# Performance work log

Hardware: AMD Instinct MI355X
Metric: run time of the kernel (lower is better)

Reference implementation:

```python
"""Chunk-causal hybrid streaming-encoder trunk, YOCO-style dual path.

Layers 0..N_A-1 (mixer A): causal width-4 depthwise conv + RG-LRU recurrence (Griffin recurrent block).
After the last A layer (including its channel mixer) one shared K/V is projected from the residual stream.
Layers N_A..DEPTH-1 (mixer B): differential attention (Diff-Transformer) over that shared K/V with a
block-causal chunk mask (CHUNK frames), NoPE, own query projection per layer.
Every layer: half-step SwiGLU -> token mixer -> half-step SwiGLU (macaron). Every sub-layer is
sandwich-RMSNormed (pre and post) and adaLN-modulated (shift, scale, gate) by the per-sequence vector c.

Inputs: x (BATCH, SEQ, D_MODEL) float32, c (BATCH, D_MODEL) float32, plus weights.
Output: (BATCH, SEQ, D_MODEL).
"""
import math
import jax, jax.numpy as jnp
from jax import lax

D_MODEL = 2048
BATCH = 2
SEQ = 4096
DEPTH = 2

CHUNK = 64
N_A = DEPTH // 2
N_B = DEPTH - N_A
N_SUB = 3
D_FF = 3 * D_MODEL
D_RNN = D_MODEL
LRU_BLOCK = 256
LRU_HEADS = D_RNN // LRU_BLOCK
CONV_WIDTH = 4
LRU_C = 8.0
N_HEADS = 8
HEAD_DIM = D_MODEL // (2 * N_HEADS)
V_DIM = 2 * HEAD_DIM
Q_BLOCK = 128
NORM_EPS = 1e-6


def rmsnorm(x, g):
    xf = x.astype(jnp.float32)
    y = xf * lax.rsqrt(jnp.mean(xf * xf, axis=-1, keepdims=True) + NORM_EPS)
    return (y * g.astype(jnp.float32)).astype(x.dtype)


def swiglu(h, w_in, w_out):
    g, u = jnp.split(h @ w_in, 2, axis=-1)
    return (jax.nn.silu(g) * u) @ w_out


def modulated_sublayer(x, fn, g_pre, g_post, mod_j, weight):
    shift = mod_j[:, None, 0]
    scale = mod_j[:, None, 1]
    gate = mod_j[:, None, 2]
    h = rmsnorm(x, g_pre) * (1.0 + scale) + shift
    return x + weight * gate * rmsnorm(fn(h), g_post)


def causal_depthwise_conv(x, w, b):
    S = x.shape[1]
    xp = jnp.pad(x, ((0, 0), (CONV_WIDTH - 1, 0), (0, 0)))
    y = b
    for k in range(CONV_WIDTH):
        y = y + xp[:, k:k + S] * w[k]
    return y


def rglru(x, w_a, b_a, w_x, b_x, lam):
    B, S, C = x.shape
    xb = x.reshape(B, S, LRU_HEADS, LRU_BLOCK)
    r = jax.nn.sigmoid(jnp.einsum('bshi,hij->bshj', xb, w_a).reshape(B, S, C) + b_a)
    i = jax.nn.sigmoid(jnp.einsum('bshi,hij->bshj', xb, w_x).reshape(B, S, C) + b_x)
    log_a = -LRU_C * r.astype(jnp.float32) * jax.nn.softplus(-lam.astype(jnp.float32))
    a = jnp.exp(log_a)
    u = jnp.sqrt(-jnp.expm1(2.0 * log_a)) * (i * x).astype(jnp.float32)

    def combine(left, right):
        a_l, h_l = left
        a_r, h_r = right
        return a_l * a_r, a_r * h_l + h_r

    _, h = lax.associative_scan(combine, (a, u), axis=1)
    return h.astype(x.dtype)


def recurrent_mixer(h, w_in, conv_w, conv_b, w_a, b_a, w_x, b_x, lam, w_out):
    y, xr = jnp.split(h @ w_in, 2, axis=-1)
    xr = causal_depthwise_conv(xr, conv_w, conv_b)
    xr = rglru(xr, w_a, b_a, w_x, b_x, lam)
    return (jax.nn.gelu(y) * xr) @ w_out


def shared_kv(x, c_act, g_kv, w_kv_mod, b_kv_mod, w_kv):
    B, S, _ = x.shape
    shift, scale = jnp.split(c_act @ w_kv_mod + b_kv_mod, 2, axis=-1)
    h = rmsnorm(x, g_kv) * (1.0 + scale[:, None]) + shift[:, None]
    k, v = jnp.split(h @ w_kv, 2, axis=-1)
    return (k.reshape(B, S, N_HEADS, 2, HEAD_DIM), v.reshape(B, S, N_HEADS, V_DIM))


def diff_attention(h, k, v, w_q, lam_qk, g_sub, w_o, lam_init):
    B, S, _ = h.shape
    q = (h @ w_q).reshape(B, S, N_HEADS, 2, HEAD_DIM)
    lq = lam_qk.astype(jnp.float32)
    lam = jnp.exp(jnp.sum(lq[0] * lq[1])) - jnp.exp(jnp.sum(lq[2] * lq[3])) + lam_init
    key_chunk = jnp.arange(S) // CHUNK
    scale = HEAD_DIM ** -0.5
    vf = v.astype(jnp.float32)

    def block(i):
        q0 = i * Q_BLOCK
        qb = lax.dynamic_slice_in_dim(q, q0, Q_BLOCK, axis=1)
        s = jnp.einsum('bqhcd,bkhcd->bhcqk', qb, k).astype(jnp.float32) * scale
        q_chunk = (q0 + jnp.arange(Q_BLOCK)) // CHUNK
        mask = key_chunk[None, :] <= q_chunk[:, None]
        p = jax.nn.softmax(jnp.where(mask, s, -jnp.inf), axis=-1)
        attn = p[:, :, 0] - lam * p[:, :, 1]
        return jnp.einsum('bhqk,bkhe->bqhe', attn, vf)

    o = lax.map(block, jnp.arange(S // Q_BLOCK))
    o = jnp.moveaxis(o, 0, 1).reshape(B, S, N_HEADS, V_DIM)
    o = rmsnorm(o, g_sub) * (1.0 - lam_init)
    return o.reshape(B, S, N_HEADS * V_DIM).astype(h.dtype) @ w_o


def setup_inputs(seed: int = 0) -> dict:
    key = jax.random.key(seed)
    ks = iter(jax.random.split(key, 32))
    f32 = jnp.float32
    D = D_MODEL

    def nrm(shape, std):
        return jax.random.normal(next(ks), shape, f32) * std

    u = jax.random.uniform(next(ks), (N_A, D_RNN), f32, 0.9, 0.999)
    a0 = u ** (1.0 / LRU_C)
    lru_lambda = jnp.log(a0) - jnp.log1p(-a0)
    return {
        'x': nrm((BATCH, SEQ, D), 1.0),
        'c': nrm((BATCH, D), 1.0),
        'w_mod': nrm((DEPTH, D, 3 * N_SUB * D), 0.5 * D ** -0.5),
        'b_mod': nrm((DEPTH, 3 * N_SUB * D), 0.02),
        'norm_gain': 1.0 + nrm((DEPTH, 2 * N_SUB, D), 0.02),
        'w_ffn_in': nrm((DEPTH, 2, D, 2 * D_FF), D ** -0.5),
        'w_ffn_out': nrm((DEPTH, 2, D_FF, D), D_FF ** -0.5),
        'lru_w_in': nrm((N_A, D, 2 * D_RNN), D ** -0.5),
        'lru_conv_w': nrm((N_A, CONV_WIDTH, D_RNN), CONV_WIDTH ** -0.5),
        'lru_conv_b': nrm((N_A, D_RNN), 0.02),
        'lru_w_a': nrm((N_A, LRU_HEADS, LRU_BLOCK, LRU_BLOCK), LRU_BLOCK ** -0.5),
        'lru_b_a': nrm((N_A, D_RNN), 0.02),
        'lru_w_x': nrm((N_A, LRU_HEADS, LRU_BLOCK, LRU_BLOCK), LRU_BLOCK ** -0.5),
        'lru_b_x': nrm((N_A, D_RNN), 0.02),
        'lru_lambda': lru_lambda,
        'lru_w_out': nrm((N_A, D_RNN, D), D_RNN ** -0.5),
        'kv_gain': 1.0 + nrm((D,), 0.02),
        'kv_w_mod': nrm((D, 2 * D), 0.5 * D ** -0.5),
        'kv_b_mod': nrm((2 * D,), 0.02),
        'w_kv': nrm((D, N_HEADS * 2 * HEAD_DIM + N_HEADS * V_DIM), D ** -0.5),
        'attn_w_q': nrm((N_B, D, N_HEADS * 2 * HEAD_DIM), D ** -0.5),
        'attn_lambda_qk': nrm((N_B, 4, HEAD_DIM), 0.1),
        'attn_sub_gain': 1.0 + nrm((N_B, V_DIM), 0.02),
        'attn_w_o': nrm((N_B, N_HEADS * V_DIM, D), (N_HEADS * V_DIM) ** -0.5),
    }


def reference(x, c, w_mod, b_mod, norm_gain, w_ffn_in, w_ffn_out,
              lru_w_in, lru_conv_w, lru_conv_b, lru_w_a, lru_b_a, lru_w_x, lru_b_x,
              lru_lambda, lru_w_out, kv_gain, kv_w_mod, kv_b_mod, w_kv,
              attn_w_q, attn_lambda_qk, attn_sub_gain, attn_w_o):
    B = x.shape[0]
    c_act = jax.nn.silu(c)
    k = None
    v = None
    for l in range(DEPTH):
        if l == N_A:
            k, v = shared_kv(x, c_act, kv_gain, kv_w_mod, kv_b_mod, w_kv)
        mod = (c_act @ w_mod[l] + b_mod[l]).reshape(B, N_SUB, 3, D_MODEL)
        g = norm_gain[l]
        x = modulated_sublayer(x, lambda h: swiglu(h, w_ffn_in[l, 0], w_ffn_out[l, 0]),
                               g[0], g[1], mod[:, 0], 0.5)
        if l < N_A:
            j = l
            mixer = lambda h: recurrent_mixer(h, lru_w_in[j], lru_conv_w[j], lru_conv_b[j],
                                              lru_w_a[j], lru_b_a[j], lru_w_x[j], lru_b_x[j],
                                              lru_lambda[j], lru_w_out[j])
        else:
            j = l - N_A
            lam_init = 0.8 - 0.6 * math.exp(-0.3 * l)
            mixer = lambda h: diff_attention(h, k, v, attn_w_q[j], attn_lambda_qk[j],
                                             attn_sub_gain[j], attn_w_o[j], lam_init)
        x = modulated_sublayer(x, mixer, g[2], g[3], mod[:, 1], 1.0)
        x = modulated_sublayer(x, lambda h: swiglu(h, w_ffn_in[l, 1], w_ffn_out[l, 1]),
                               g[4], g[5], mod[:, 2], 0.5)
    return x
```

## Files before the change

### kernel.hip

```cpp
#include <hip/hip_runtime.h>
#include <hip/hip_bf16.h>
#include <cstdio>
#include <cstdint>
#define MK_PER_PHASE 0
namespace pg8 {
#define PG8_LAS __attribute__((address_space(3)))
typedef unsigned short bf16_t;
typedef short bf16x8 __attribute__((ext_vector_type(8)));
typedef float f32x4 __attribute__((ext_vector_type(4)));
typedef float f32x2 __attribute__((ext_vector_type(2)));
typedef unsigned u32x4 __attribute__((ext_vector_type(4)));
constexpr int BM = 256, BK = 64, HALF = 128, HTB = HALF * BK * 2  , STAGE_BYTES = 8 * HTB, NXCD = 8, WGM = 8;

__host__ __device__ __forceinline__ int lds_byte(int r, int c) { const int st = (r >> 4) * 2 + (c >> 5), rr = r & 15, cc = c & 31, ob = rr * 64 + cc * 2; return st * 1024 + (ob ^ (((ob >> 9) & 1) << 5)); }
__host__ __device__ __forceinline__ void stage_rc(int b, int& R, int& C) { const int st = b / 1024, sb = b % 1024, swz = sb ^ (((sb >> 9) & 1) << 5); R = (st >> 1) * 16 + swz / 64; C = (st & 1) * 32 + (swz % 64) / 2; }
__host__ __device__ __forceinline__ int perm32(int rho) { const int n = rho >> 4, i = rho & 15; return 8 * (i >> 2) + 4 * n + (i & 3); }

struct Unit { int pm, pn; };
struct Gemm { const bf16_t* A; const bf16_t* Bt; int M, N, K, lda, agrp; };

struct StaticOrder {
    int nM, nN, nwg, G, c;
    __host__ __device__ void init(int M, int N, int G_, int c_) { nM = M / BM; nN = N / BM; nwg = nM * nN; G = G_; c = c_; }
    __host__ __device__ bool next(int i, Unit& u) const {
        const long L = (long)i * G + c; if (L >= nwg) return false;
        int wgid = (int)L; { const int q = nwg / NXCD, r = nwg % NXCD, xcd = wgid % NXCD, off = wgid / NXCD; wgid = (xcd < r ? xcd * (q + 1) : r * (q + 1) + (xcd - r) * q) + off; }
        const int nig = WGM * nN, gid = wgid / nig, fm = gid * WGM, gsz = (nM - fm) < WGM ? (nM - fm) : WGM;
        u.pm = fm + ((wgid % nig) % gsz); u.pn = (wgid % nig) / gsz; return true;
    }
    __device__ __forceinline__ void a_ready(const Unit&) const {}
    __device__ __forceinline__ void done(const Unit&) const {}
};

__device__ __forceinline__ unsigned cvt_pk_bf16(float lo, float hi) { unsigned r; asm volatile("v_cvt_pk_bf16_f32 %0, %1, %2" : "=v"(r) : "v"(lo), "v"(hi)); return r; }
__device__ __forceinline__ float bf_lo(unsigned w) { return __uint_as_float(w << 16); }
__device__ __forceinline__ float bf_hi(unsigned w) { return __uint_as_float(w & 0xffff0000u); }
__device__ __forceinline__ float sigmoidf_(float v) { return __builtin_amdgcn_rcpf(1.0f + __builtin_amdgcn_exp2f(-1.4426950408889634f * v)); }
__device__ __forceinline__ float siluf_(float v) { return v * sigmoidf_(v); }
__device__ __forceinline__ float gelu_tanh_(float v) { const float t = 1.5957691216057308f * (v + 0.044715f * v * v * v); return v * sigmoidf_(t); }

struct EpiF32 {
    static constexpr bool PERM = false, AFTER_DRAIN = false;
    float* C; int ldc;
    __device__ __forceinline__ void operator()(const f32x4 (&acc)[2][2][4][2], const Unit& u, int wr, int wc, int fr, int fq) const {
        const int row0 = u.pm * BM + wr * 64 + fr, col0 = u.pn * BM + wc * 32 + 4 * fq;
#pragma unroll
        for (int ai = 0; ai < 2; ++ai)
#pragma unroll
            for (int m = 0; m < 4; ++m) { float* rowp = C + (size_t)(row0 + ai * HALF + m * 16) * ldc + col0;
#pragma unroll
                for (int bj = 0; bj < 2; ++bj)
#pragma unroll
                    for (int n = 0; n < 2; ++n) *(f32x4*)(rowp + bj * HALF + n * 16) = acc[ai][bj][m][n]; }
    }
};
struct EpiBf16 {
    static constexpr bool PERM = true, AFTER_DRAIN = false;
    bf16_t* O; int ldc; int split_cols; size_t split_stride;
    __device__ __forceinline__ void operator()(const f32x4 (&acc)[2][2][4][2], const Unit& u, int wr, int wc, int fr, int fq) const {
        const int row0 = u.pm * BM + wr * 64 + fr; int colt = u.pn * BM; bf16_t* base = O;
        if (split_cols) { const int t = colt / split_cols; base += (size_t)t * split_stride; colt -= t * split_cols; }
        const int col0 = colt + wc * 32 + 8 * fq;
#pragma unroll
        for (int ai = 0; ai < 2; ++ai)
#pragma unroll
            for (int m = 0; m < 4; ++m) { bf16_t* rowp = base + (size_t)(row0 + ai * HALF + m * 16) * ldc + col0;
#pragma unroll
                for (int bj = 0; bj < 2; ++bj) { const f32x4 v0 = acc[ai][bj][m][0], v1 = acc[ai][bj][m][1];
                    u32x4 w; w.x = cvt_pk_bf16(v0[0], v0[1]); w.y = cvt_pk_bf16(v0[2], v0[3]); w.z = cvt_pk_bf16(v1[0], v1[1]); w.w = cvt_pk_bf16(v1[2], v1[3]);
                    *(u32x4*)(rowp + bj * HALF) = w; } }
    }
};
struct EpiSwiglu {
    static constexpr bool PERM = true, AFTER_DRAIN = false;
    bf16_t* O; int ldc;
    __device__ __forceinline__ void operator()(const f32x4 (&acc)[2][2][4][2], const Unit& u, int wr, int wc, int fr, int fq) const {
        const int row0 = u.pm * BM + wr * 64 + fr, col0 = u.pn * HALF + wc * 32 + 8 * fq;
#pragma unroll
        for (int ai = 0; ai < 2; ++ai)
#pragma unroll
            for (int m = 0; m < 4; ++m) { bf16_t* rowp = O + (size_t)(row0 + ai * HALF + m * 16) * ldc + col0;
                float o[8];
#pragma unroll
                for (int n = 0; n < 2; ++n)
#pragma unroll
                    for (int i = 0; i < 4; ++i) o[4 * n + i] = siluf_(acc[ai][0][m][n][i]) * acc[ai][1][m][n][i];
                u32x4 w; w.x = cvt_pk_bf16(o[0], o[1]); w.y = cvt_pk_bf16(o[2], o[3]); w.z = cvt_pk_bf16(o[4], o[5]); w.w = cvt_pk_bf16(o[6], o[7]);
                *(u32x4*)rowp = w; }
    }
};
struct EpiLruIn {
    static constexpr bool PERM = true, AFTER_DRAIN = false;
    bf16_t* O0; bf16_t* O1; int ldc; int nsplit;
    __device__ __forceinline__ void operator()(const f32x4 (&acc)[2][2][4][2], const Unit& u, int wr, int wc, int fr, int fq) const {
        const bool act = u.pn < nsplit; bf16_t* base = act ? O0 : O1;
        const int row0 = u.pm * BM + wr * 64 + fr, col0 = (act ? u.pn : u.pn - nsplit) * BM + wc * 32 + 8 * fq;
#pragma unroll
        for (int ai = 0; ai < 2; ++ai)
#pragma unroll
            for (int m = 0; m < 4; ++m) { bf16_t* rowp = base + (size_t)(row0 + ai * HALF + m * 16) * ldc + col0;
#pragma unroll
                for (int bj = 0; bj < 2; ++bj) { f32x4 v0 = acc[ai][bj][m][0], v1 = acc[ai][bj][m][1];
                    if (act) {
#pragma unroll
                        for (int i = 0; i < 4; ++i) { v0[i] = gelu_tanh_(v0[i]); v1[i] = gelu_tanh_(v1[i]); } }
                    u32x4 w; w.x = cvt_pk_bf16(v0[0], v0[1]); w.y = cvt_pk_bf16(v0[2], v0[3]); w.z = cvt_pk_bf16(v1[0], v1[1]); w.w = cvt_pk_bf16(v1[2], v1[3]);
                    *(u32x4*)(rowp + bj * HALF) = w; } }
    }
};
__device__ __forceinline__ float neg_expm1_(float z) {
    const float s = -z * (1.0f + z * (0.5f + z * (0.16666667f + z * (0.041666668f + z * (0.008333334f + z * 0.0013888889f)))));
    const float d = 1.0f - __builtin_amdgcn_exp2f(1.4426950408889634f * z);
    return z > -0.5f ? s : d;
}
struct EpiGates {
    static constexpr bool PERM = true, AFTER_DRAIN = false;
    const bf16_t* X; float* Aout; float* Uout; int ldc; const float* gc;
    __device__ __forceinline__ void operator()(const f32x4 (&acc)[2][2][4][2], const Unit& u, int wr, int wc, int fr, int fq) const {
        const int row0 = u.pm * BM + wr * 64 + fr, ch0 = (u.pn >> 1) * BM + (u.pn & 1) * HALF + wc * 32 + 8 * fq;
#pragma unroll
        for (int n = 0; n < 2; ++n) {
            const f32x4 ba = *(const f32x4*)(gc + ch0 + 4 * n), bx = *(const f32x4*)(gc + ldc + ch0 + 4 * n), sp8 = *(const f32x4*)(gc + 2 * ldc + ch0 + 4 * n);
#pragma unroll
            for (int ai = 0; ai < 2; ++ai)
#pragma unroll
                for (int m = 0; m < 4; ++m) { const size_t off = (size_t)(row0 + ai * HALF + m * 16) * ldc + ch0 + 4 * n;
                    const f32x2 xw = *(const f32x2*)(X + off);
                    const unsigned w0 = __float_as_uint(xw.x), w1 = __float_as_uint(xw.y);
                    const f32x4 xv = {bf_lo(w0), bf_hi(w0), bf_lo(w1), bf_hi(w1)};
                    f32x4 av, uv;
#pragma unroll
                    for (int e = 0; e < 4; ++e) { const float r = sigmoidf_(acc[ai][0][m][n][e] + ba[e]), ig = sigmoidf_(acc[ai][1][m][n][e] + bx[e]), la = -sp8[e] * r;
                        av[e] = __builtin_amdgcn_exp2f(1.4426950408889634f * la); uv[e] = __builtin_sqrtf(neg_expm1_(2.0f * la)) * (ig * xv[e]); }
                    *(f32x4*)(Aout + off) = av; *(f32x4*)(Uout + off) = uv; asm volatile("" ::: "memory"); }
        }
    }
};
template <class Epi, class Sched, bool ALIGN_EPI>
__device__ __forceinline__ void gemm_phase(PG8_LAS unsigned char* lds, const Gemm g, const Sched& S, const Epi& E) {
    int tid = threadIdx.x; asm volatile("" : "+v"(tid)); const int wid = __builtin_amdgcn_readfirstlane(tid >> 6), lane = tid & 63, wr = wid >> 2, wc = wid & 3, fr = lane & 15, fq = lane >> 4;
    const int K = g.K, nt = K / BK, lda = g.lda;
    unsigned voffA[2], voffB[2];
#pragma unroll
    for (int i = 0; i < 2; ++i) { int R, C; stage_rc(tid * 16 + i * 8192, R, C); const int Rb = Epi::PERM ? ((R & ~31) + perm32(R & 31)) : R;
        voffA[i] = (unsigned)(R * lda + C) * 2u; voffB[i] = (unsigned)(Rb * K + C) * 2u; }
    const size_t kstep = (size_t)(BK * 2);
    const size_t hstepA = (size_t)HALF * lda * 2, hstepB = (size_t)HALF * K * 2;
    const size_t tstepA = 2 * hstepA, tstepB = 2 * hstepB;
    const unsigned ldsw = (unsigned)wid * 1024u;
    const int aoff = lds_byte(wr * 64 + fr, fq * 8), boff = lds_byte(wc * 32 + fr, fq * 8);
#define PG8_SA(b, h) (((b) * 2 + (h)) * HTB)
#define PG8_SB(b, h) ((4 + (b) * 2 + (h)) * HTB)
#define PG8_STAGE(bufoff, gbase, voff) do { _Pragma("unroll") for (int _i = 0; _i < 2; ++_i) \
        __builtin_amdgcn_global_load_lds((const unsigned*)((const char*)(gbase) + (voff)[_i]), (PG8_LAS unsigned*)(lds + (bufoff) + ldsw + _i * 8192), 16, 0, 0); } while (0)
#define PG8_LDA(dst, b, h) do { _Pragma("unroll") for (int m = 0; m < 4; ++m) _Pragma("unroll") for (int k = 0; k < 2; ++k) dst[m][k] = *(const PG8_LAS bf16x8*)(lds + PG8_SA(b, h) + aoff + m * 2048 + k * 1024); } while (0)
#define PG8_LDB(dst, b, h) do { _Pragma("unroll") for (int n = 0; n < 2; ++n) _Pragma("unroll") for (int k = 0; k < 2; ++k) dst[n][k] = *(const PG8_LAS bf16x8*)(lds + PG8_SB(b, h) + boff + n * 2048 + k * 1024); } while (0)
#define PG8_MMA(ai, bj, At, Bt) do { __builtin_amdgcn_s_setprio(1); _Pragma("unroll") for (int m = 0; m < 4; ++m) _Pragma("unroll") for (int n = 0; n < 2; ++n) _Pragma("unroll") for (int k = 0; k < 2; ++k) \
        acc[ai][bj][m][n] = __builtin_amdgcn_mfma_f32_16x16x32_bf16(Bt[n][k], At[m][k], acc[ai][bj][m][n], 0, 0, 0); __builtin_amdgcn_s_setprio(0); } while (0)
#define PG8_WAIT_V(n) asm volatile("s_waitcnt vmcnt(" #n ")" ::: "memory")
#define PG8_WAIT_L(n) asm volatile("s_waitcnt lgkmcnt(" #n ")" ::: "memory")
#define PG8_BAR __builtin_amdgcn_s_barrier()
#define PG8_SCHED __builtin_amdgcn_sched_barrier(0)
#define PG8_APTR(u_) ((const char*)g.A + (size_t)(u_).pm * tstepA + (size_t)(((u_).pn >> 1) * g.agrp) * 2)
#define PG8_BPTR(u_) ((const char*)g.Bt + (size_t)(u_).pn * tstepB)
    Unit cur, nxt; int ui = 0;
    if (!S.next(0, cur)) return;
    f32x4 acc[2][2][4][2];
#pragma unroll
    for (int a = 0; a < 2; ++a)
#pragma unroll
        for (int b = 0; b < 2; ++b)
#pragma unroll
            for (int m = 0; m < 4; ++m)
#pragma unroll
                for (int n = 0; n < 2; ++n) acc[a][b][m][n] = (f32x4){0.f, 0.f, 0.f, 0.f};
    bf16x8 At[4][2], B0[2][2], B1[2][2];
    const char* cA = PG8_APTR(cur); const char* cB = PG8_BPTR(cur);
    S.a_ready(cur);
    PG8_STAGE(PG8_SB(0, 0), cB, voffB); PG8_STAGE(PG8_SB(0, 1), cB + hstepB, voffB); PG8_STAGE(PG8_SA(0, 0), cA, voffA); PG8_STAGE(PG8_SA(0, 1), cA + hstepA, voffA);
    if (wr == 1) PG8_BAR;
    PG8_WAIT_V(2); PG8_BAR;
    PG8_STAGE(PG8_SB(1, 0), cB + kstep, voffB); PG8_STAGE(PG8_SA(1, 0), cA + kstep, voffA); PG8_STAGE(PG8_SB(1, 1), cB + hstepB + kstep, voffB);
    PG8_WAIT_V(6); PG8_BAR;
    for (;;) {
        const bool has_next = S.next(ui + 1, nxt);
        const char* nA = has_next ? PG8_APTR(nxt) : cA; const char* nB = has_next ? PG8_BPTR(nxt) : cB;
        for (int t = 0; t < nt; t += 2) {
            const bool last = (t == nt - 2);
            const char* a1 = cA + (size_t)(t + 1) * kstep;
            const char* a2 = last ? nA : cA + (size_t)(t + 2) * kstep; const char* b2 = last ? nB : cB + (size_t)(t + 2) * kstep;
            const char* a3 = a2 + kstep; const char* b3 = b2 + kstep;
            if (last && has_next) S.a_ready(nxt);
            PG8_LDB(B0, 0, 0); PG8_LDB(B1, 0, 1); PG8_SCHED; PG8_LDA(At, 0, 0); PG8_STAGE(PG8_SA(1, 1), a1 + hstepA, voffA);
            PG8_WAIT_V(8); PG8_WAIT_L(0); PG8_BAR; PG8_MMA(0, 0, At, B0); PG8_MMA(0, 1, At, B1); PG8_BAR; PG8_SCHED;
            PG8_LDA(At, 0, 1); PG8_STAGE(PG8_SB(0, 0), b2, voffB); PG8_STAGE(PG8_SB(0, 1), b2 + hstepB, voffB); PG8_STAGE(PG8_SA(0, 0), a2, voffA);
            PG8_WAIT_V(8); PG8_WAIT_L(0); PG8_BAR; PG8_MMA(1, 0, At, B0); PG8_MMA(1, 1, At, B1); PG8_BAR; PG8_SCHED;
            PG8_LDB(B0, 1, 0); PG8_LDB(B1, 1, 1); PG8_SCHED; PG8_LDA(At, 1, 0); PG8_STAGE(PG8_SA(0, 1), a2 + hstepA, voffA);
            PG8_WAIT_V(8); PG8_WAIT_L(0); PG8_BAR; PG8_MMA(0, 0, At, B0); PG8_MMA(0, 1, At, B1); PG8_BAR; PG8_SCHED;
            PG8_LDA(At, 1, 1); PG8_STAGE(PG8_SB(1, 0), b3, voffB); PG8_STAGE(PG8_SB(1, 1), b3 + hstepB, voffB); PG8_STAGE(PG8_SA(1, 0), a3, voffA);
            PG8_WAIT_V(8); PG8_WAIT_L(0); PG8_BAR; PG8_MMA(1, 0, At, B0); PG8_MMA(1, 1, At, B1); PG8_BAR; PG8_SCHED;
        }
        if constexpr (ALIGN_EPI) { if (wr == 0) PG8_BAR; }
        E(acc, cur, wr, wc, fr, fq); S.done(cur);
        if (!has_next) break;
#pragma unroll
        for (int a = 0; a < 2; ++a)
#pragma unroll
            for (int b = 0; b < 2; ++b)
#pragma unroll
                for (int m = 0; m < 4; ++m)
#pragma unroll
                    for (int n = 0; n < 2; ++n) acc[a][b][m][n] = (f32x4){0.f, 0.f, 0.f, 0.f};
        cur = nxt; cA = nA; cB = nB; ++ui;
        if constexpr (ALIGN_EPI) { if (wr == 1) PG8_BAR; }
    }
    PG8_WAIT_V(0);
    if constexpr (!ALIGN_EPI) { if (wr == 0) PG8_BAR; }
    PG8_BAR;
#undef PG8_SA
#undef PG8_SB
#undef PG8_STAGE
#undef PG8_LDA
#undef PG8_LDB
#undef PG8_MMA
#undef PG8_WAIT_V
#undef PG8_WAIT_L
#undef PG8_BAR
#undef PG8_SCHED
#undef PG8_APTR
#undef PG8_BPTR
}
}
namespace attn {
using bf16 = __hip_bfloat16;
typedef short bf16x8 __attribute__((ext_vector_type(8)));
typedef short s16x4 __attribute__((ext_vector_type(4)));
typedef float f32x16 __attribute__((ext_vector_type(16)));
typedef float f32x4 __attribute__((ext_vector_type(4)));
typedef unsigned u32x4 __attribute__((ext_vector_type(4)));
template <class A, class Bt> struct same_t { static constexpr bool v = false; };
template <class A> struct same_t<A, A> { static constexpr bool v = true; };
constexpr int D = 128;
constexpr int QP = 2048, KVP = 2048, OP = 4096;
constexpr int CHUNKM1 = 63;
constexpr float THR = 8.f;
constexpr bool WSKIP = false;
constexpr float SCALE = 0.08838834764831845f;
constexpr int NW = 8, QBLK = 32, KVBLK = 64, QB = NW * QBLK;
constexpr int SHM_V = KVBLK * D * 2, SHM_K = KVBLK * D * 2;
constexpr int LDS_BYTES = 2 * SHM_V + 2 * SHM_K + NW * 64 * 4;
#define KSWZ(row, colB) ((row) * 256 + ((colB) ^ (((row) & 7) << 4)))
#define SBAR() __builtin_amdgcn_sched_barrier(0)
__device__ __forceinline__ int v_st(int k, int c) { const int kk = (k & ~0xC) | ((k & 4) << 1) | ((k & 8) >> 1); return ((kk >> 3) * 4 + (c >> 5)) * 512 + ((kk & 7) * 32 + (c & 31)) * 2; }
__device__ __forceinline__ int v_rd_base(int lane) { return ((lane & 3) << 3) | (((lane >> 2) & 3) << 6) | (((lane >> 4) & 1) << 5) | (((lane >> 5) & 1) << 8); }
constexpr int v_rd_off(int d0, int ks, int half) { return d0 * 512 + ks * 4096 + half * 2048; }
__device__ __forceinline__ int crow(int r, int hi) { return (r & 3) + 8 * (r >> 2) + 4 * hi; }
__device__ __forceinline__ unsigned cvtpk(float lo, float hi) {
    unsigned r; asm volatile("v_cvt_pk_bf16_f32 %0, %1, %2" : "=v"(r) : "v"(lo), "v"(hi)); return r;
}
__device__ __forceinline__ bf16x8 pack8(f32x4 a, f32x4 b) {
    u32x4 w = {cvtpk(a[0], a[1]), cvtpk(a[2], a[3]), cvtpk(b[0], b[1]), cvtpk(b[2], b[3])};
    return *reinterpret_cast<bf16x8*>(&w);
}
template <class T> __device__ __forceinline__ bf16x8 load8(const T* p) {
    if constexpr (same_t<T, float>::v) { return pack8(*(const f32x4*)p, *(const f32x4*)(p + 4)); }
    else { return *reinterpret_cast<const bf16x8*>(p); }
}
__device__ __forceinline__ void mask_tile(f32x16& p0, f32x16& p1, int dq, unsigned W) {
    const float NEG = -__builtin_inff();
#pragma unroll
    for (int r = 0; r < 16; ++r) {
        const int c = (r & 3) + 8 * (r >> 2);
        if ((unsigned)(dq - c) >= W) p0[r] = NEG;
        if ((unsigned)(dq - c - 32) >= W) p1[r] = NEG;
    }
}
__device__ __forceinline__ void partialSM(f32x16& p0, f32x16& p1, float& m_reg, float& mn, float& alpha) {
    float pmax = p0[0]; for (int r = 1; r < 16; ++r) pmax = fmaxf(pmax, p0[r]); for (int r = 0; r < 16; ++r) pmax = fmaxf(pmax, p1[r]);
    { auto rr = __builtin_amdgcn_permlane32_swap(__float_as_uint(pmax), __float_as_uint(pmax), false, false);
      pmax = fmaxf(__uint_as_float(rr[0]), __uint_as_float(rr[1])); }
    constexpr float C2 = 1.4426950408889634f * SCALE;
    if (__builtin_expect(__all((pmax - m_reg) * SCALE <= THR), 1)) { mn = m_reg; alpha = 1.f; }
    else { mn = fmaxf(m_reg, pmax); alpha = __builtin_amdgcn_exp2f((m_reg - mn) * C2); m_reg = mn; }
    const float mnL = -mn * C2;
    for (int r = 0; r < 16; ++r) p0[r] = fmaf(p0[r], C2, mnL); for (int r = 0; r < 16; ++r) p1[r] = fmaf(p1[r], C2, mnL);
    for (int r = 0; r < 16; ++r) p0[r] = __builtin_amdgcn_exp2f(p0[r]);
}
__device__ __forceinline__ void finishSM(f32x16& p0, f32x16& p1, float alpha, float& l_reg, bf16x8& pa0, bf16x8& pa1, bf16x8& pa2, bf16x8& pa3) {
    for (int r = 0; r < 16; ++r) p1[r] = __builtin_amdgcn_exp2f(p1[r]);
    float ps = 0; for (int r = 0; r < 16; ++r) ps += p0[r]; for (int r = 0; r < 16; ++r) ps += p1[r];
    { auto rr = __builtin_amdgcn_permlane32_swap(__float_as_uint(ps), __float_as_uint(ps), false, false);
      ps = __uint_as_float(rr[0]) + __uint_as_float(rr[1]); }
    l_reg = l_reg * alpha + ps;
#define PK4(P, B_, OUT) do { unsigned a0 = cvtpk(P[B_+0], P[B_+1]), a1 = cvtpk(P[B_+2], P[B_+3]);                          \
        unsigned b0 = cvtpk(P[B_+4], P[B_+5]), b1 = cvtpk(P[B_+6], P[B_+7]);                                             \
        auto r0 = __builtin_amdgcn_permlane32_swap(a0, b0, false, false); auto r1 = __builtin_amdgcn_permlane32_swap(a1, b1, false, false); \
        u32x4 w = {r0[0], r1[0], r0[1], r1[1]}; OUT = *reinterpret_cast<bf16x8*>(&w); } while (0)
    PK4(p0, 0, pa0); PK4(p0, 8, pa1); PK4(p1, 0, pa2); PK4(p1, 8, pa3);
#undef PK4
}
template <int KB, bool SK>
__device__ __forceinline__ void qkt(f32x16& p0, f32x16& p1, const char* K_lds, int r32, int hi, const bf16x8* qr, bool act) {
    if (SK && !act) { const float NEG = -__builtin_inff();
#pragma unroll
        for (int r = 0; r < 16; ++r) { p0[r] = NEG; p1[r] = NEG; } return; }
    p0 = f32x16{}; p1 = f32x16{};
    const char* kb[4];
#pragma unroll
    for (int dd = 0; dd < 4; ++dd) kb[dd] = K_lds + KB * SHM_K + KSWZ(r32, (dd * 16 + hi * 8) * 2);
#pragma unroll
    for (int d0 = 0; d0 < 8; ++d0) { const char* a = kb[d0 & 3] + (d0 >> 2) * 128;
        bf16x8 b0 = *reinterpret_cast<const bf16x8*>(a);
        bf16x8 b1 = *reinterpret_cast<const bf16x8*>(a + 32 * 256);
        p0 = __builtin_amdgcn_mfma_f32_32x32x16_bf16(b0, qr[d0], p0, 0, 0, 0);
        p1 = __builtin_amdgcn_mfma_f32_32x32x16_bf16(b1, qr[d0], p1, 0, 0, 0); }
}
template <int VB, bool SK>
__device__ __forceinline__ void pv_tile(f32x16* o, int vb0, bf16x8 pa0, bf16x8 pa1, bf16x8 pa2, bf16x8 pa3, bool act) {
    if (SK && !act) return;
#define TRRD(dst, off) asm volatile("ds_read_b64_tr_b16 %0, %1 offset:%2" : "=&v"(dst) : "v"(vb0), "i"(off) : "memory")
#define PV_D0(d0) do { s16x4 l0, l1, l2, l3, h0, h1, h2, h3; constexpr int b_ = VB * SHM_V + v_rd_off(d0, 0, 0);     \
        TRRD(l0, b_); TRRD(h0, b_ + 2048); TRRD(l1, b_ + 4096); TRRD(h1, b_ + 6144); TRRD(l2, b_ + 8192); TRRD(h2, b_ + 10240); TRRD(l3, b_ + 12288); TRRD(h3, b_ + 14336); \
        asm volatile("s_waitcnt lgkmcnt(0)" ::: "memory"); SBAR();                 \
        o[d0] = __builtin_amdgcn_mfma_f32_32x32x16_bf16(pa0, (bf16x8){l0[0], l0[1], l0[2], l0[3], h0[0], h0[1], h0[2], h0[3]}, o[d0], 0, 0, 0);   \
        o[d0] = __builtin_amdgcn_mfma_f32_32x32x16_bf16(pa1, (bf16x8){l1[0], l1[1], l1[2], l1[3], h1[0], h1[1], h1[2], h1[3]}, o[d0], 0, 0, 0);   \
        o[d0] = __builtin_amdgcn_mfma_f32_32x32x16_bf16(pa2, (bf16x8){l2[0], l2[1], l2[2], l2[3], h2[0], h2[1], h2[2], h2[3]}, o[d0], 0, 0, 0);   \
        o[d0] = __builtin_amdgcn_mfma_f32_32x32x16_bf16(pa3, (bf16x8){l3[0], l3[1], l3[2], l3[3], h3[0], h3[1], h3[2], h3[3]}, o[d0], 0, 0, 0); } while (0)
    PV_D0(0); PV_D0(1); PV_D0(2); PV_D0(3);
#undef PV_D0
#undef TRRD
}

template <class TIn, class TOut> struct BlockRef { const TIn* Q; const TIn* K; const TIn* V; TOut* O; int P0; };
template <class TIn> struct Seam {
    bf16x8 qr[8];
    bf16x8 st_v0, st_v1, st_k0, st_k1; f32x4 sf0, sf1, sf2, sf3;
    f32x4 tq[16];
};
__device__ __forceinline__ int swa_jlo(int P0, int W) { const int lowk = P0 - W + 1; return lowk > 0 ? lowk / KVBLK : 0; }
#define ROW(p, k0, rr) ((p) + (size_t)((k0) + (rr)) * KVP + sc)
#define VMW() asm volatile("s_waitcnt vmcnt(0)" ::: "memory")
#define VMWN(n) asm volatile("s_waitcnt vmcnt(%0)" :: "i"(n) : "memory")
#define SLOAD_H(Kp, Vp, k0) do { S.st_v0 = load8<TIn>(ROW(Vp, k0, sr)); S.st_v1 = load8<TIn>(ROW(Vp, k0, 32 + sr));              \
                         S.st_k0 = load8<TIn>(ROW(Kp, k0, sr)); S.st_k1 = load8<TIn>(ROW(Kp, k0, 32 + sr)); } while (0)
#define SWRITE_HK(bf) do { *(bf16x8*)(K_lds + (bf) * SHM_K + kws) = S.st_k0; *(bf16x8*)(K_lds + (bf) * SHM_K + kws + 32 * 256) = S.st_k1; } while (0)
#define SWRITE_HV(bf) do { *(bf16x8*)(V_lds + (bf) * SHM_V + vst0) = S.st_v0; *(bf16x8*)(V_lds + (bf) * SHM_V + vst1) = S.st_v1; } while (0)
#define SWRITE_H(bf) do { SWRITE_HV(bf); SWRITE_HK(bf); } while (0)
#define SLOAD_F(p, k0) do { S.sf0 = *(const f32x4*)ROW(p, k0, sr); S.sf1 = *(const f32x4*)(ROW(p, k0, sr) + 4);                \
                            S.sf2 = *(const f32x4*)ROW(p, k0, 32 + sr); S.sf3 = *(const f32x4*)(ROW(p, k0, 32 + sr) + 4); } while (0)
#define SWRITE_KF(bf) do { *(bf16x8*)(K_lds + (bf) * SHM_K + kws) = pack8(S.sf0, S.sf1); *(bf16x8*)(K_lds + (bf) * SHM_K + kws + 32 * 256) = pack8(S.sf2, S.sf3); } while (0)
#define SWRITE_VF(bf) do { *(bf16x8*)(V_lds + (bf) * SHM_V + vst0) = pack8(S.sf0, S.sf1); *(bf16x8*)(V_lds + (bf) * SHM_V + vst1) = pack8(S.sf2, S.sf3); } while (0)
template <class TIn, class TOut>
__device__ __forceinline__ void causal_swa_prime(const BlockRef<TIn, TOut>& cur, int W, char* lds, Seam<TIn>& S) {
    constexpr bool F32 = same_t<TIn, float>::v;
    int tid = threadIdx.x; asm volatile("" : "+v"(tid)); const int wid = __builtin_amdgcn_readfirstlane(tid >> 6), lane = tid & 63, r32 = lane & 31, hi = lane >> 5;
    const int sr = tid >> 4, sc = (tid & 15) * 8, kws = KSWZ(sr, sc * 2); char* K_lds = lds + 2 * SHM_V;
    const int kb0 = swa_jlo(cur.P0, W) * KVBLK;
    for (int d0 = 0; d0 < 8; ++d0) S.qr[d0] = load8<TIn>(cur.Q + (size_t)(wid * QBLK + r32) * QP + d0 * 16 + hi * 8);
    if constexpr (F32) { SLOAD_F((const float*)cur.K, kb0); VMW(); SWRITE_KF(0); SBAR(); SLOAD_F((const float*)cur.V, kb0); }
    else { SLOAD_H(cur.K, cur.V, kb0); VMW(); SWRITE_HK(0); }
    __syncthreads();
}
template <class TIn, class TOut>
__device__ __forceinline__ void causal_swa_block(const BlockRef<TIn, TOut>& cur, const BlockRef<TIn, TOut>& nxt, int skv, int W, char* lds, Seam<TIn>& S) {
    constexpr bool F32 = same_t<TIn, float>::v;
    int tid = threadIdx.x; asm volatile("" : "+v"(tid)); const int wid = __builtin_amdgcn_readfirstlane(tid >> 6), lane = tid & 63, r32 = lane & 31, hi = lane >> 5;
    const int j_lo = swa_jlo(cur.P0, W);
    int j_hi = (cur.P0 + QB - 1) / KVBLK + 1; if (j_hi > skv / KVBLK) j_hi = skv / KVBLK;
    const int NT = j_hi - j_lo;
    const int kbn = swa_jlo(nxt.P0, W) * KVBLK;
    const int qlo = (cur.P0 + wid * QBLK) | (CHUNKM1), qm = qlo - 4 * hi;
    char* V_lds = lds; char* K_lds = lds + 2 * SHM_V;
    float* ws = (float*)(lds + 2 * SHM_V + 2 * SHM_K) + wid * 64; float* li_l = ws, * al_l = ws + 32;
    float m_reg = -1e30f, l_reg = 0; f32x16 o[4] = {};
    const int sr = tid >> 4, sc = (tid & 15) * 8, vst0 = v_st(sr, sc), vst1 = v_st(32 + sr, sc), kws = KSWZ(sr, sc * 2);
    const int vb0 = (int)(uintptr_t)V_lds + v_rd_base(lane);
    const TIn* Kh = cur.K; const TIn* Vh = cur.V;
#define RESC(a) do { if (__any((a) < 1.f)) { if (hi == 0) al_l[r32] = (a); asm volatile("s_waitcnt lgkmcnt(0)" ::: "memory");              \
                     for (int d_ = 0; d_ < 4; ++d_) for (int r = 0; r < 16; ++r) o[d_][r] *= al_l[crow(r, hi)]; } } while (0)
#define KBASE(t) ((j_lo + (t)) * KVBLK)
#define ACT(t) (KBASE(t) <= qlo + QBLK - 1 && KBASE(t) + KVBLK - 1 >= qlo - W + 1)
#define MASKT(P0_, P1_, t) do { const int kb_ = KBASE(t); if ((!SK || ACT(t)) && (kb_ + KVBLK - 1 > qlo || kb_ <= qlo + QBLK - 1 - W)) mask_tile(P0_, P1_, qm - kb_, (unsigned)W); } while (0)
    constexpr int NQL = F32 ? 16 : 8;
    constexpr bool SK = WSKIP && !F32;
#define SEAM_K0() do { VMWN(NQL); if constexpr (F32) { SWRITE_KF(0); SBAR(); SLOAD_F((const float*)nxt.V, kbn); } else { SWRITE_HK(0); } SBAR(); } while (0)
    f32x16 pA0, pA1, pB0, pB1; float mnA, mnB, alA, alB; bf16x8 pa0, pa1, pa2, pa3;
    if constexpr (F32) { VMW(); SWRITE_VF(0); SBAR(); } else { SWRITE_HV(0); SBAR(); }
    if (NT > 1) { if constexpr (F32) SLOAD_F((const float*)Kh, KBASE(1)); else SLOAD_H(Kh, Vh, KBASE(1)); }
    SBAR(); qkt<0, SK>(pA0, pA1, K_lds, r32, hi, S.qr, ACT(0));
    if constexpr (F32) { if (NT > 1) { VMW(); SWRITE_KF(1); SBAR(); SLOAD_F((const float*)Vh, KBASE(1)); } }
    MASKT(pA0, pA1, 0); partialSM(pA0, pA1, m_reg, mnA, alA);
    if (NT > 1) { VMW(); if constexpr (F32) { SWRITE_VF(1); SBAR(); if (NT > 2) SLOAD_F((const float*)Kh, KBASE(2)); } else SWRITE_H(1); }
    __syncthreads();
#define HALF_STEP(PX0, PX1, mnX, alX, PY0, PY1, alY, t, KB, VB, SB) do {                                                      \
        SBAR(); qkt<KB, SK>(PX0, PX1, K_lds, r32, hi, S.qr, ACT(t));                                             \
        finishSM(PY0, PY1, alY, l_reg, pa0, pa1, pa2, pa3); SBAR();                                                           \
        if ((t) + 1 < NT) { if constexpr (F32) { VMW(); SWRITE_KF(SB); SBAR(); SLOAD_F((const float*)Vh, KBASE((t) + 1)); }  \
                            else { SLOAD_H(Kh, Vh, KBASE((t) + 1)); } SBAR(); }                                               \
        pv_tile<VB, SK>(o, vb0, pa0, pa1, pa2, pa3, ACT((t) - 1)); MASKT(PX0, PX1, (t)); partialSM(PX0, PX1, m_reg, mnX, alX);                                        \
        __syncthreads();                                                                                                      \
        if ((t) + 1 < NT) { VMW(); if constexpr (F32) { SWRITE_VF(SB); SBAR(); if ((t) + 2 < NT) SLOAD_F((const float*)Kh, KBASE((t) + 2)); } \
                            else { SWRITE_H(SB); } }                                                                          \
        RESC(alX); __syncthreads(); } while (0)
    for (int t = 1; t + 1 < NT; t += 2) {
        HALF_STEP(pB0, pB1, mnB, alB, pA0, pA1, alA, t, 1, 0, 0);
        HALF_STEP(pA0, pA1, mnA, alA, pB0, pB1, alB, t + 1, 0, 1, 1);
    }
    const bool even = (NT & 1) == 0;
    if (even) { SBAR(); qkt<1, SK>(pB0, pB1, K_lds, r32, hi, S.qr, ACT(NT - 1)); SBAR(); }
#define QROW(e) (nxt.Q + (size_t)(wid * QBLK + r32) * QP + ((e) >> 1) * 16 + hi * 8 + ((e) & 1) * 4)
    if constexpr (F32) { SLOAD_F((const float*)nxt.K, kbn); SBAR();
#pragma unroll
        for (int e = 0; e < 8; ++e) S.tq[e] = *(const f32x4*)QROW(e); }
    else { SLOAD_H(nxt.K, nxt.V, kbn); SBAR();
#pragma unroll
        for (int d0 = 0; d0 < 8; ++d0) S.qr[d0] = load8<TIn>(nxt.Q + (size_t)(wid * QBLK + r32) * QP + d0 * 16 + hi * 8); }
    SBAR();
    finishSM(pA0, pA1, alA, l_reg, pa0, pa1, pa2, pa3); SBAR();
    if constexpr (F32) {
#pragma unroll
        for (int e = 8; e < 16; ++e) S.tq[e] = *(const f32x4*)QROW(e); SBAR(); }
#undef QROW
    pv_tile<0, SK>(o, vb0, pa0, pa1, pa2, pa3, ACT(even ? NT - 2 : NT - 1));
    if (even) { MASKT(pB0, pB1, NT - 1); partialSM(pB0, pB1, m_reg, mnB, alB); __syncthreads(); RESC(alB);
        finishSM(pB0, pB1, alB, l_reg, pa0, pa1, pa2, pa3); SBAR(); pv_tile<1, SK>(o, vb0, pa0, pa1, pa2, pa3, ACT(NT - 1)); }
    SBAR(); SEAM_K0();
    if (hi == 0) li_l[r32] = l_reg; asm volatile("s_waitcnt lgkmcnt(0)" ::: "memory");
    float rli[16];
#pragma unroll
    for (int r = 0; r < 16; ++r) rli[r] = __builtin_amdgcn_rcpf(li_l[crow(r, hi)]);
    TOut* Ow = cur.O + (size_t)(wid * QBLK) * OP;
#pragma unroll
    for (int r = 0; r < 16; ++r) { const int orow = crow(r, hi);
#pragma unroll
        for (int d0 = 0; d0 < 4; ++d0) { const float v = o[d0][r] * rli[r];
            if constexpr (same_t<TOut, float>::v) { Ow[(size_t)orow * OP + d0 * 32 + r32] = v; }
            else { const float vn = __shfl_xor(v, 1);
                   if ((r32 & 1) == 0) *(unsigned*)(Ow + (size_t)orow * OP + d0 * 32 + r32) = cvtpk(v, vn); } } }
    if constexpr (F32) {
#pragma unroll
        for (int d0 = 0; d0 < 8; ++d0) S.qr[d0] = pack8(S.tq[2 * d0], S.tq[2 * d0 + 1]); }
    __syncthreads();
#undef RESC
#undef KBASE
#undef ACT
#undef MASKT
#undef SEAM_K0
#undef HALF_STEP
}
#undef ROW
#undef VMW
#undef VMWN
#undef SLOAD_H
#undef SWRITE_HK
#undef SWRITE_HV
#undef SWRITE_H
#undef SLOAD_F
#undef SWRITE_KF
#undef SWRITE_VF
}
constexpr int NWAVES = 8;
constexpr int NPH = 27;
#ifndef MK_PER_PHASE
#define MK_PER_PHASE 0
#endif
#ifndef MK_STOP_AFTER
#define MK_STOP_AFTER (NPH - 1)
#endif

constexpr int BATCH = 2, SEQ = 4096, DM = 2048, M = BATCH * SEQ, DFF = 6144, NMOD = 18432, NMODT = 2 * NMOD + 4096;
constexpr int NH = 8, VD = 256, LRUB = 256;
constexpr float NORM_EPS = 1e-6f;
constexpr float LAM_INIT = 0.35550906759096315f;

constexpr size_t MiB = 1u << 20;
constexpr size_t WS_CTL = 0, CTL_ZERO_BYTES = 1 * MiB;
constexpr size_t WS_MODP = 2 * MiB, WS_MOD = 8 * MiB, WS_AGP = 9 * MiB, WS_AGH = 11 * MiB, WS_SAGP = 13 * MiB, WS_SAGH = 14 * MiB, WS_GC = 15 * MiB;
constexpr size_t WS_WG = 16 * MiB, WS_WLIN = 18 * MiB, WS_WLOUT = 34 * MiB, WS_WKV = 42 * MiB, WS_WQ = 58 * MiB, WS_WO = 66 * MiB;
constexpr size_t WS_WFIN = 74 * MiB, WS_WFOUT = 266 * MiB;
constexpr size_t WS_XS = 362 * MiB, WS_Y = 426 * MiB, WS_H = 490 * MiB, WS_HKV = 522 * MiB, WS_ACT = 554 * MiB;
constexpr size_t WS_YG = 650 * MiB, WS_XR = 682 * MiB, WS_XRC = 714 * MiB, WS_A = 746 * MiB, WS_U = 810 * MiB, WS_HG = 874 * MiB;
constexpr size_t WS_Q = 906 * MiB, WS_K = 938 * MiB, WS_V = 970 * MiB, WS_OC = 1002 * MiB, WS_ON = 1066 * MiB, WS_END = 1098 * MiB;
constexpr int CW_BAR = 4096;

constexpr int RING_OFF = 0, RING_BYTES = 131072;
constexpr int LDSCTL_OFF = RING_BYTES, MISC_OFF = LDSCTL_OFF + 320;
constexpr int LDS_BYTES = 147456;

#define GAS __attribute__((address_space(1)))
#define LAS __attribute__((address_space(3)))
typedef unsigned short bf16;
typedef unsigned v4u __attribute__((ext_vector_type(4)));
typedef unsigned v2u __attribute__((ext_vector_type(2)));
typedef float f32x4 __attribute__((ext_vector_type(4)));
#define LDS_WAIT() asm volatile("s_waitcnt lgkmcnt(0)" ::: "memory")
#define VM_WAIT() asm volatile("s_waitcnt vmcnt(0)" ::: "memory")
__device__ __forceinline__ unsigned f2bf(float f) { unsigned u = __builtin_bit_cast(unsigned, f); return (u + 0x7fffu + ((u >> 16) & 1u)) >> 16; }
__device__ __forceinline__ unsigned pk2(float lo, float hi) { return f2bf(lo) | (f2bf(hi) << 16); }
__device__ __forceinline__ float bflo(unsigned w) { return __uint_as_float(w << 16); }
__device__ __forceinline__ float bfhi(unsigned w) { return __uint_as_float(w & 0xffff0000u); }
__device__ __forceinline__ float wave_sum(float v) {
#pragma unroll
    for (int o = 1; o < 64; o <<= 1) v += __shfl_xor(v, o);
    return v;
}
__device__ __forceinline__ float silu_f(float v) { return v / (1.0f + __expf(-v)); }
#define XB_TMO      128
#define XB_XCNT(j)  (256  + 64 * (j))
#define XB_XSUB(j)  (1280 + 64 * (j))
#define XB_XGEN(j)  (2304 + 64 * (j))
#define XB_TOP      3328
#define XB_TOPGEN   3392
#define XCD_BAR_WORDS 3456
#define XB_SPIN_CAP (1u << 18)

__device__ __forceinline__ unsigned xb_ld(unsigned* p)              { return __hip_atomic_load(p, __ATOMIC_RELAXED, __HIP_MEMORY_SCOPE_AGENT); }
__device__ __forceinline__ unsigned xb_add(unsigned* p, unsigned v) { return __hip_atomic_fetch_add(p, v, __ATOMIC_RELAXED, __HIP_MEMORY_SCOPE_AGENT); }
__device__ __forceinline__ unsigned xb_xcc_id() { return (unsigned)__builtin_amdgcn_s_getreg((3 << 11) | 20) & 0xFu; }
#define XB_SPIN(cond, bar) do { unsigned _sp = 0; while (cond) { __builtin_amdgcn_s_sleep(1); \
    if ((++_sp & 255u) == 0u) { if (xb_ld(&(bar)[XB_TMO])) break; if (_sp > XB_SPIN_CAP) { atomicAdd(&(bar)[XB_TMO], 1u); break; } } } } while (0)

struct XcdBarrier {
    unsigned* bar; unsigned x;
    volatile LAS unsigned* st;
};

__device__ __forceinline__ XcdBarrier xcd_barrier_post(unsigned* bar, volatile LAS unsigned* st) {
    XcdBarrier b; b.bar = bar; b.x = xb_xcc_id(); b.st = st;
    if (threadIdx.x == 0) (void)xb_add(&bar[XB_XCNT(b.x)], 1u);
    return b;
}
__device__ __forceinline__ void xcd_barrier_complete(unsigned* bar, unsigned x, unsigned& nloc, unsigned& nx) {
    const unsigned G = gridDim.x * gridDim.y * gridDim.z;
    unsigned sum, cnt, mine, sp = 0u;
    for (;;) {
        sum = 0u; cnt = 0u; mine = 0u;
#pragma unroll
        for (unsigned j = 0; j < 16; ++j) { const unsigned c = xb_ld(&bar[XB_XCNT(j)]); sum += c; cnt += (c > 0u) ? 1u : 0u; mine = (j == x) ? c : mine; }
        if (sum == G) break;
        __builtin_amdgcn_s_sleep(1);
        if ((++sp & 255u) == 0u) { if (xb_ld(&bar[XB_TMO])) break; if (sp > XB_SPIN_CAP) { atomicAdd(&bar[XB_TMO], 1u); break; } }
    }
    nloc = mine > 0u ? mine : 1u; nx = cnt > 0u ? cnt : 1u;
}

__device__ __forceinline__ void xcd_barrier(const XcdBarrier& b) {
    asm volatile("s_waitcnt vmcnt(0)" ::: "memory");
    __syncthreads();
    if (threadIdx.x == 0) {
        unsigned* bar = b.bar;
        __builtin_amdgcn_s_waitcnt(0);
        unsigned nloc = b.st[0], nx = b.st[1];
        if (nloc == 0u) { xcd_barrier_complete(bar, b.x, nloc, nx); b.st[0] = nloc; b.st[1] = nx; }
        const unsigned old = xb_add(&bar[XB_XSUB(b.x)], 1u);
        const unsigned gen = old / nloc;
        if (old + 1u == (gen + 1u) * nloc) {
            __builtin_amdgcn_fence(__ATOMIC_RELEASE, "agent");
            asm volatile("s_waitcnt vmcnt(0)" ::: "memory");
            const unsigned og = xb_add(&bar[XB_TOP], 1u);
            const unsigned tg = og / nx;
            if (og + 1u == (tg + 1u) * nx) xb_add(&bar[XB_TOPGEN], 1u);
            else XB_SPIN(xb_ld(&bar[XB_TOPGEN]) == tg, bar);
            __builtin_amdgcn_fence(__ATOMIC_ACQUIRE, "agent");
            xb_add(&bar[XB_XGEN(b.x)], 1u);
            asm volatile("s_waitcnt vmcnt(0)" ::: "memory");
        } else {
            XB_SPIN(xb_ld(&bar[XB_XGEN(b.x)]) == gen, bar);
            __builtin_amdgcn_fence(__ATOMIC_ACQUIRE, "agent");
            asm volatile("s_waitcnt vmcnt(0)" ::: "memory");
        }
    }
    __syncthreads();
}
struct Ctx {
    LAS unsigned char* lds;
    int tid, lane, wave, G, vcu, gw, NGW;
};

__device__ __forceinline__ void transpose_item(const float* W, int ldw, int k0, int n0, bf16* WT, int Kdst, int dst_row0, LAS float* scr, int lane) {
#pragma unroll 8
    for (int i = 0; i < 32; ++i) { const int kk = 2 * i + (lane >> 5); scr[kk * 33 + (lane & 31)] = W[(size_t)(k0 + kk) * ldw + n0 + (lane & 31)]; }
    LDS_WAIT(); asm volatile("" ::: "memory");
    const int c = lane & 7;
#pragma unroll
    for (int j = 0; j < 4; ++j) { const int n = (lane >> 3) + 8 * j; const LAS float* s = scr + (8 * c) * 33 + n;
        v4u o; o.x = pk2(s[0 * 33], s[1 * 33]); o.y = pk2(s[2 * 33], s[3 * 33]); o.z = pk2(s[4 * 33], s[5 * 33]); o.w = pk2(s[6 * 33], s[7 * 33]);
        *(GAS v4u*)(WT + (size_t)(dst_row0 + n) * Kdst + k0 + 8 * c) = o; }
    LDS_WAIT(); asm volatile("" ::: "memory");
}
typedef const float* const __attribute__((address_space(4)))* InTab;
__device__ __forceinline__ void p0_prologue(const Ctx& X, InTab in, unsigned char* ws) {
    LAS float* scr = (LAS float*)(X.lds + RING_OFF + X.wave * 16384);
    constexpr int I_MOD = (NMODT / 256) * 16;
    constexpr int I_FIN = (DM / 64) * (2 * DFF / 32), I_FOUT = (DFF / 64) * (DM / 32), I_LIN = (DM / 64) * (2 * DM / 32), I_G = 16 * 32;
    constexpr int I_SQ = (DM / 64) * (DM / 32), I_KV = (DM / 64) * (2 * DM / 32);
    constexpr int NITEMS = I_MOD + 4 * I_FIN + 4 * I_FOUT + I_LIN + I_G + I_SQ + I_KV + I_SQ + I_SQ;
    for (int it = X.gw; it < NITEMS; it += X.NGW) {
        int r = it;
        if (r < I_MOD) {
            const int cg = r >> 4, kc = r & 15; const float* W; int ldw, cc;
            if (cg < 72) { W = in[2]; ldw = NMOD; cc = cg * 256; } else if (cg < 144) { W = in[2] + (size_t)DM * NMOD; ldw = NMOD; cc = (cg - 72) * 256; } else { W = in[17]; ldw = 4096; cc = (cg - 144) * 256; }
            const int kb = kc * 128;
            float ca[2][2];
#pragma unroll
            for (int b = 0; b < 2; ++b)
#pragma unroll
                for (int hh = 0; hh < 2; ++hh) ca[b][hh] = silu_f(in[1][b * DM + kb + hh * 64 + X.lane]);
            f32x4 acc0 = {0.f, 0.f, 0.f, 0.f}, acc1 = {0.f, 0.f, 0.f, 0.f};
            const float* wp = W + (size_t)kb * ldw + cc + 4 * X.lane;
#pragma unroll
            for (int hh = 0; hh < 2; ++hh) {
#pragma unroll 16
                for (int kk = 0; kk < 64; ++kk) {
                    const f32x4 w = *(const GAS f32x4*)(wp + (size_t)(hh * 64 + kk) * ldw);
                    const float s0 = __uint_as_float(__builtin_amdgcn_readlane(__float_as_uint(ca[0][hh]), kk));
                    const float s1 = __uint_as_float(__builtin_amdgcn_readlane(__float_as_uint(ca[1][hh]), kk));
                    acc0 += w * s0; acc1 += w * s1; }
            }
            *(GAS f32x4*)((float*)(ws + WS_MODP) + (size_t)(kc * 2 + 0) * NMODT + cg * 256 + 4 * X.lane) = acc0;
            *(GAS f32x4*)((float*)(ws + WS_MODP) + (size_t)(kc * 2 + 1) * NMODT + cg * 256 + 4 * X.lane) = acc1;
            continue; }
        r -= I_MOD;
        if (r < 4 * I_FIN) {
            const int mi = r / I_FIN, q = r % I_FIN; constexpr int nblk = 2 * DFF / 32; const int kb = q / nblk, nb = q % nblk, n0 = 32 * nb;
            const int nn = n0 < DFF ? n0 : n0 - DFF; const int drow = (nn >> 7) * 256 + (n0 < DFF ? 0 : 128) + (nn & 127);
            transpose_item(in[5] + (size_t)mi * DM * 2 * DFF, 2 * DFF, 64 * kb, n0, (bf16*)(ws + WS_WFIN) + (size_t)mi * 2 * DFF * DM, DM, drow, scr, X.lane); continue; }
        r -= 4 * I_FIN;
        if (r < 4 * I_FOUT) { const int mi = r / I_FOUT, q = r % I_FOUT; constexpr int nblk = DM / 32; const int kb = q / nblk, nb = q % nblk;
            transpose_item(in[6] + (size_t)mi * DFF * DM, DM, 64 * kb, 32 * nb, (bf16*)(ws + WS_WFOUT) + (size_t)mi * DM * DFF, DFF, 32 * nb, scr, X.lane); continue; }
        r -= 4 * I_FOUT;
        if (r < I_LIN) { constexpr int nblk = 2 * DM / 32; const int kb = r / nblk, nb = r % nblk;
            transpose_item(in[7], 2 * DM, 64 * kb, 32 * nb, (bf16*)(ws + WS_WLIN), DM, 32 * nb, scr, X.lane); continue; }
        r -= I_LIN;
        if (r < I_G) { const int g = r >> 5, q = r & 31, head = g >> 1, which = g & 1, kb = q >> 3, nb = q & 7, n0 = 32 * nb;
            const float* W = (which ? in[12] : in[10]) + (size_t)head * LRUB * LRUB;
            const int drow = (head * 2 + (n0 >> 7)) * 256 + which * 128 + (n0 & 127);
            transpose_item(W, LRUB, 64 * kb, n0, (bf16*)(ws + WS_WG), LRUB, drow, scr, X.lane); continue; }
        r -= I_G;
        if (r < I_SQ) { constexpr int nblk = DM / 32; const int kb = r / nblk, nb = r % nblk; transpose_item(in[15], DM, 64 * kb, 32 * nb, (bf16*)(ws + WS_WLOUT), DM, 32 * nb, scr, X.lane); continue; }
        r -= I_SQ;
        if (r < I_KV) { constexpr int nblk = 2 * DM / 32; const int kb = r / nblk, nb = r % nblk; transpose_item(in[19], 2 * DM, 64 * kb, 32 * nb, (bf16*)(ws + WS_WKV), DM, 32 * nb, scr, X.lane); continue; }
        r -= I_KV;
        if (r < I_SQ) { constexpr int nblk = DM / 32; const int kb = r / nblk, nb = r % nblk; transpose_item(in[20], DM, 64 * kb, 32 * nb, (bf16*)(ws + WS_WQ), DM, 32 * nb, scr, X.lane); continue; }
        r -= I_SQ;
        { constexpr int nblk = DM / 32; const int kb = r / nblk, nb = r % nblk; transpose_item(in[23], DM, 64 * kb, 32 * nb, (bf16*)(ws + WS_WO), DM, 32 * nb, scr, X.lane); }
    }
}
__device__ __forceinline__ void p1_modreduce(const Ctx& X, const float* modp, const float* b_mod, const float* kv_b_mod, float* mod,
                                             const float* b_a, const float* b_x, const float* lam, float* gc) {
    for (int idx = blockIdx.x * (NWAVES * 64) + X.tid; idx < 2 * NMODT; idx += X.G * NWAVES * 64) {
        const int b = idx / NMODT, col = idx % NMODT;
        float s = col < 2 * NMOD ? b_mod[col] : kv_b_mod[col - 2 * NMOD];
#pragma unroll
        for (int kc = 0; kc < 16; ++kc) s += modp[(size_t)(kc * 2 + b) * NMODT + col];
        mod[idx] = s;
    }
    for (int ch = blockIdx.x * (NWAVES * 64) + X.tid; ch < DM; ch += X.G * NWAVES * 64) {
        const float z = -lam[ch];
        gc[ch] = b_a[ch]; gc[DM + ch] = b_x[ch]; gc[2 * DM + ch] = 8.0f * (fmaxf(z, 0.f) + log1pf(expf(-fabsf(z))));
    }
}

struct NormArgs { const float* xin; const float* y; float* xout; bf16* h1; bf16* h2; float wgt;
                  const float *gpost, *gate;
                  const float *gpre1, *scale1, *shift1, *gpre2, *scale2, *shift2; };
__device__ __forceinline__ void norm_phase(const Ctx& X, const NormArgs& a) {
    LAS float* V = (LAS float*)(X.lds + RING_OFF);
    for (int it = blockIdx.x; it < M / 32; it += X.G) {
        const int b = (it * 32) / SEQ;
        for (int c = X.tid; c < DM; c += NWAVES * 64) {
            if (a.y)  V[c] = a.wgt * a.gate[(size_t)b * NMODT + c] * a.gpost[c];
            if (a.h1) { V[DM + c] = a.gpre1[c] * (1.0f + a.scale1[(size_t)b * NMODT + c]); V[2 * DM + c] = a.shift1[(size_t)b * NMODT + c]; }
            if (a.h2) { V[3 * DM + c] = a.gpre2[c] * (1.0f + a.scale2[(size_t)b * NMODT + c]); V[4 * DM + c] = a.shift2[(size_t)b * NMODT + c]; }
        }
        __syncthreads();
#pragma unroll 1
        for (int rr = 0; rr < 4; ++rr) {
            const size_t row = (size_t)it * 32 + X.wave * 4 + rr;
            f32x4 xv[8];
#pragma unroll
            for (int j = 0; j < 8; ++j) xv[j] = *(const GAS f32x4*)(a.xin + row * DM + 256 * j + 4 * X.lane);
            if (a.y) {
                f32x4 yv[8]; float ss = 0.f;
#pragma unroll
                for (int j = 0; j < 8; ++j) { yv[j] = *(const GAS f32x4*)(a.y + row * DM + 256 * j + 4 * X.lane); ss += (yv[j].x * yv[j].x + yv[j].y * yv[j].y) + (yv[j].z * yv[j].z + yv[j].w * yv[j].w); }
                const float rs = 1.0f / sqrtf(wave_sum(ss) * (1.0f / DM) + NORM_EPS);
#pragma unroll
                for (int j = 0; j < 8; ++j) { const f32x4 ca = *(const LAS f32x4*)(V + 256 * j + 4 * X.lane); xv[j] += ca * (yv[j] * rs); }
            }
            asm volatile("" ::: "memory");
            if (a.xout) {
#pragma unroll
                for (int j = 0; j < 8; ++j) *(GAS f32x4*)(a.xout + row * DM + 256 * j + 4 * X.lane) = xv[j];
            }
            if (a.h1 || a.h2) {
                float ss = 0.f;
#pragma unroll
                for (int j = 0; j < 8; ++j) ss += (xv[j].x * xv[j].x + xv[j].y * xv[j].y) + (xv[j].z * xv[j].z + xv[j].w * xv[j].w);
                const float rs = 1.0f / sqrtf(wave_sum(ss) * (1.0f / DM) + NORM_EPS);
                asm volatile("" ::: "memory");
                if (a.h1) {
#pragma unroll
                    for (int j = 0; j < 8; ++j) { const f32x4 cb = *(const LAS f32x4*)(V + DM + 256 * j + 4 * X.lane), cc = *(const LAS f32x4*)(V + 2 * DM + 256 * j + 4 * X.lane);
                        const f32x4 h = xv[j] * rs * cb + cc; v2u o; o.x = pk2(h.x, h.y); o.y = pk2(h.z, h.w);
                        *(GAS v2u*)(a.h1 + row * DM + 256 * j + 4 * X.lane) = o; }
                }
                asm volatile("" ::: "memory");
                if (a.h2) {
#pragma unroll
                    for (int j = 0; j < 8; ++j) { const f32x4 cb = *(const LAS f32x4*)(V + 3 * DM + 256 * j + 4 * X.lane), cc = *(const LAS f32x4*)(V + 4 * DM + 256 * j + 4 * X.lane);
                        const f32x4 h = xv[j] * rs * cb + cc; v2u o; o.x = pk2(h.x, h.y); o.y = pk2(h.z, h.w);
                        *(GAS v2u*)(a.h2 + row * DM + 256 * j + 4 * X.lane) = o; }
                }
            }
        }
        __syncthreads();
    }
}

__device__ __forceinline__ void conv_phase(const Ctx& X, const bf16* xr, const float* cw, const float* cb, bf16* xrc) {
    for (int w4 = X.gw; w4 < M / 4; w4 += X.NGW) {
        const int row0 = 4 * w4, t0 = row0 % SEQ;
#pragma unroll 1
        for (int j = 0; j < 4; ++j) {
            const int ch0 = j * 512 + 8 * X.lane;
            float wv[4][8], bv[8];
#pragma unroll
            for (int k = 0; k < 4; ++k) { const f32x4 w0 = *(const GAS f32x4*)(cw + k * DM + ch0), w1 = *(const GAS f32x4*)(cw + k * DM + ch0 + 4);
                wv[k][0] = w0.x; wv[k][1] = w0.y; wv[k][2] = w0.z; wv[k][3] = w0.w; wv[k][4] = w1.x; wv[k][5] = w1.y; wv[k][6] = w1.z; wv[k][7] = w1.w; }
            { const f32x4 b0 = *(const GAS f32x4*)(cb + ch0), b1 = *(const GAS f32x4*)(cb + ch0 + 4); bv[0] = b0.x; bv[1] = b0.y; bv[2] = b0.z; bv[3] = b0.w; bv[4] = b1.x; bv[5] = b1.y; bv[6] = b1.z; bv[7] = b1.w; }
            float xin[7][8];
#pragma unroll
            for (int i = 0; i < 7; ++i) {
                v4u w = {0u, 0u, 0u, 0u};
                if (t0 - 3 + i >= 0) w = *(const GAS v4u*)(xr + (size_t)(row0 - 3 + i) * DM + ch0);
                xin[i][0] = bflo(w.x); xin[i][1] = bfhi(w.x); xin[i][2] = bflo(w.y); xin[i][3] = bfhi(w.y); xin[i][4] = bflo(w.z); xin[i][5] = bfhi(w.z); xin[i][6] = bflo(w.w); xin[i][7] = bfhi(w.w); }
#pragma unroll
            for (int r = 0; r < 4; ++r) { float o[8];
#pragma unroll
                for (int e = 0; e < 8; ++e) { float s = bv[e];
#pragma unroll
                    for (int k = 0; k < 4; ++k) s += wv[k][e] * xin[r + k][e];
                    o[e] = s; }
                v4u w; w.x = pk2(o[0], o[1]); w.y = pk2(o[2], o[3]); w.z = pk2(o[4], o[5]); w.w = pk2(o[6], o[7]);
                *(GAS v4u*)(xrc + (size_t)(row0 + r) * DM + ch0) = w; }
        }
    }
}

__device__ __forceinline__ void scan_a_phase(const Ctx& X, const float* A, const float* U, float* agp, float* agh, float* sagp, float* sagh) {
    LAS float* Pl = (LAS float*)(X.lds + RING_OFF); LAS float* Hl = Pl + 8 * 256;
    for (int bi = blockIdx.x; bi < 256; bi += X.G) {
        const int b = bi >> 7, sc = (bi >> 3) & 15, cg = bi & 7, chunk = sc * 8 + X.wave, ch = cg * 256 + 4 * X.lane;
        const size_t row0 = (size_t)b * SEQ + chunk * 32;
        f32x4 P = {1.f, 1.f, 1.f, 1.f}, H = {0.f, 0.f, 0.f, 0.f};
#pragma unroll 1
        for (int tb = 0; tb < 4; ++tb) {
            f32x4 av[8], uv[8];
#pragma unroll
            for (int i = 0; i < 8; ++i) { av[i] = *(const GAS f32x4*)(A + (row0 + tb * 8 + i) * DM + ch); uv[i] = *(const GAS f32x4*)(U + (row0 + tb * 8 + i) * DM + ch); }
#pragma unroll
            for (int i = 0; i < 8; ++i) { H = av[i] * H + uv[i]; P = P * av[i]; }
        }
        *(GAS f32x4*)(agp + ((size_t)b * 128 + chunk) * DM + ch) = P; *(GAS f32x4*)(agh + ((size_t)b * 128 + chunk) * DM + ch) = H;
        *(LAS f32x4*)(Pl + X.wave * 256 + 4 * X.lane) = P; *(LAS f32x4*)(Hl + X.wave * 256 + 4 * X.lane) = H;
        __syncthreads();
        if (X.tid < 256) { float p = 1.f, h = 0.f;
#pragma unroll
            for (int w = 0; w < 8; ++w) { const float pw = Pl[w * 256 + X.tid], hw = Hl[w * 256 + X.tid]; h = pw * h + hw; p *= pw; }
            sagp[((size_t)b * 16 + sc) * DM + cg * 256 + X.tid] = p; sagh[((size_t)b * 16 + sc) * DM + cg * 256 + X.tid] = h; }
        __syncthreads();
    }
}
__device__ __forceinline__ void scan_b_phase(const Ctx& X, const float* A, const float* U, const float* agp, const float* agh, const float* sagp, const float* sagh, const bf16* yg, bf16* hg) {
    for (int bi = blockIdx.x; bi < 256; bi += X.G) {
        const int b = bi >> 7, sc = (bi >> 3) & 15, cg = bi & 7, chunk = sc * 8 + X.wave, ch = cg * 256 + 4 * X.lane;
        const size_t row0 = (size_t)b * SEQ + chunk * 32;
        f32x4 h = {0.f, 0.f, 0.f, 0.f};
        {
            f32x4 pv[15], hv[15];
#pragma unroll
            for (int s = 0; s < 15; ++s) { const int ss = s < sc ? s : 0; pv[s] = *(const GAS f32x4*)(sagp + ((size_t)b * 16 + ss) * DM + ch); hv[s] = *(const GAS f32x4*)(sagh + ((size_t)b * 16 + ss) * DM + ch); }
#pragma unroll
            for (int s = 0; s < 15; ++s) if (s < sc) h = pv[s] * h + hv[s];
        }
        {
            f32x4 pv[7], hv[7];
#pragma unroll
            for (int w = 0; w < 7; ++w) { const int ww = w < X.wave ? w : 0; pv[w] = *(const GAS f32x4*)(agp + ((size_t)b * 128 + sc * 8 + ww) * DM + ch); hv[w] = *(const GAS f32x4*)(agh + ((size_t)b * 128 + sc * 8 + ww) * DM + ch); }
#pragma unroll
            for (int w = 0; w < 7; ++w) if (w < X.wave) h = pv[w] * h + hv[w];
        }
#pragma unroll 1
        for (int tb = 0; tb < 4; ++tb) {
            f32x4 av[8], uv[8]; v2u gv[8];
#pragma unroll
            for (int i = 0; i < 8; ++i) { const size_t o = (row0 + tb * 8 + i) * DM + ch; av[i] = *(const GAS f32x4*)(A + o); uv[i] = *(const GAS f32x4*)(U + o); gv[i] = *(const GAS v2u*)(yg + o); }
#pragma unroll
            for (int i = 0; i < 8; ++i) { h = av[i] * h + uv[i];
                v2u o; o.x = pk2(h.x * bflo(gv[i].x), h.y * bfhi(gv[i].x)); o.y = pk2(h.z * bflo(gv[i].y), h.w * bfhi(gv[i].y));
                *(GAS v2u*)(hg + (row0 + tb * 8 + i) * DM + ch) = o; }
        }
    }
}

__device__ __forceinline__ void headnorm_phase(const Ctx& X, const bf16* oc, const float* lqk, const float* gsub, bf16* on) {
    float d01 = lqk[X.lane] * lqk[128 + X.lane] + lqk[64 + X.lane] * lqk[192 + X.lane];
    float d23 = lqk[256 + X.lane] * lqk[384 + X.lane] + lqk[320 + X.lane] * lqk[448 + X.lane];
    d01 = wave_sum(d01); d23 = wave_sum(d23);
    const float lam = expf(d01) - expf(d23) + LAM_INIT;
    const f32x4 gs = *(const GAS f32x4*)(gsub + 4 * X.lane) * (1.0f - LAM_INIT);
    for (int w4 = X.gw; w4 < M / 4; w4 += X.NGW) {
#pragma unroll 1
        for (int rr = 0; rr < 4; ++rr) { const size_t row = (size_t)w4 * 4 + rr;
#pragma unroll
            for (int hd = 0; hd < NH; ++hd) {
                const v2u a0 = *(const GAS v2u*)(oc + row * 4096 + hd * 512 + 4 * X.lane), a1 = *(const GAS v2u*)(oc + row * 4096 + hd * 512 + 256 + 4 * X.lane);
                f32x4 o = {bflo(a0.x) - lam * bflo(a1.x), bfhi(a0.x) - lam * bfhi(a1.x), bflo(a0.y) - lam * bflo(a1.y), bfhi(a0.y) - lam * bfhi(a1.y)};
                const float ss = wave_sum((o.x * o.x + o.y * o.y) + (o.z * o.z + o.w * o.w));
                const float rs = 1.0f / sqrtf(ss * (1.0f / VD) + NORM_EPS);
                o = o * rs * gs; v2u w; w.x = pk2(o.x, o.y); w.y = pk2(o.z, o.w);
                *(GAS v2u*)(on + row * DM + hd * VD + 4 * X.lane) = w; }
        }
    }
}

struct AttnItem { int bh, qb0, qb1; };
__device__ __forceinline__ AttnItem attn_decode(int L) { AttnItem it; it.bh = L >> 3; const int x = L & 7; it.qb0 = x; it.qb1 = 15 - x; return it; }
__device__ __forceinline__ attn::BlockRef<attn::bf16, attn::bf16> attn_ref(const AttnItem& it, int pass, const bf16* Q, const bf16* K, const bf16* V, bf16* O) {
    const int qb = pass ? it.qb1 : it.qb0, b = it.bh >> 5, vh = it.bh & 31, hd = vh >> 2, c = (vh >> 1) & 1, vhalf = vh & 1;
    attn::BlockRef<attn::bf16, attn::bf16> r;
    r.Q = (const attn::bf16*)(Q + ((size_t)b * SEQ + (size_t)qb * 256) * DM + hd * 256 + c * 128);
    r.K = (const attn::bf16*)(K + (size_t)b * SEQ * DM + hd * 256 + c * 128);
    r.V = (const attn::bf16*)(V + (size_t)b * SEQ * DM + hd * 256 + vhalf * 128);
    r.O = (attn::bf16*)(O + ((size_t)b * SEQ + (size_t)qb * 256) * 4096 + hd * 512 + c * 256 + vhalf * 128);
    r.P0 = qb * 256;
    return r;
}
__device__ __forceinline__ void attn_phase(const Ctx& X, const bf16* Q, const bf16* K, const bf16* V, bf16* O, char* lds) {
    constexpr int total = 512, W = 1 << 24;
    const int stride = X.G;
    int L = X.vcu; if (L >= total) return;
    AttnItem it = attn_decode(L); int pass = 0;
    attn::BlockRef<attn::bf16, attn::bf16> cur = attn_ref(it, 0, Q, K, V, O);
    attn::Seam<attn::bf16> S;
    attn::causal_swa_prime<attn::bf16, attn::bf16>(cur, W, lds, S);
    for (;;) {
        const bool more_pass = pass == 0 && it.qb1 != it.qb0, more_item = L + stride < total, last = !more_pass && !more_item;
        AttnItem itn = it; int passn = pass + 1, Ln = L;
        if (!more_pass) { passn = 0; Ln = more_item ? L + stride : L; itn = attn_decode(Ln); }
        const attn::BlockRef<attn::bf16, attn::bf16> nxt = last ? cur : attn_ref(itn, passn, Q, K, V, O);
        attn::causal_swa_block<attn::bf16, attn::bf16>(cur, nxt, SEQ, W, lds, S);
        if (last) break;
        cur = nxt; it = itn; pass = passn; L = Ln;
    }
}
struct Args { const float* in[24]; float* out; unsigned char* ws; int ph_lo, ph_hi; };
typedef const Args __attribute__((address_space(4)))* ArgP;
__device__ __forceinline__ Ctx make_ctx(LAS unsigned char* lds) {
    Ctx X; X.lds = lds; int t = threadIdx.x; asm volatile("" : "+v"(t));
    X.tid = t; X.lane = t & 63; X.wave = __builtin_amdgcn_readfirstlane(t >> 6);
    X.G = gridDim.x; { const int bx = blockIdx.x; X.vcu = (X.G % 8 == 0) ? (bx % 8) * (X.G / 8) + bx / 8 : bx; }
    X.gw = X.vcu * NWAVES + X.wave; X.NGW = X.G * NWAVES; return X;
}
__global__ void __launch_bounds__(NWAVES * 64, 2) trunk_fwd(Args args_by_value) {
    extern __shared__ __attribute__((aligned(16))) unsigned char lds[];
    LAS unsigned char* const ldsb = (LAS unsigned char*)lds;
    volatile LAS unsigned* MISC = (volatile LAS unsigned*)(ldsb + MISC_OFF);
    ArgP ap0 = (ArgP)__builtin_amdgcn_kernarg_segment_ptr();
    for (int u = threadIdx.x; u < (LDS_BYTES - LDSCTL_OFF) / 4; u += NWAVES * 64) ((LAS unsigned*)(ldsb + LDSCTL_OFF))[u] = 0u;
    __syncthreads();
    const int lo = ap0->ph_lo, hi = ap0->ph_hi;
    XcdBarrier bar; bar.bar = (unsigned*)(ap0->ws + WS_CTL) + CW_BAR; bar.x = 0; bar.st = nullptr;
    if (!MK_PER_PHASE) bar = xcd_barrier_post((unsigned*)(ap0->ws + WS_CTL) + CW_BAR, MISC + 8);
#define GRID_BAR() do { if (!MK_PER_PHASE) xcd_barrier(bar); } while (0)
#ifndef PH_MASK
#define PH_MASK 0xFFFFFFFFu
#endif
#define IN(k) (((PH_MASK >> (k)) & 1u) && lo <= (k) && (k) < hi)
#define SEAM(k) do { if (lo <= (k) + 1 && (k) + 1 < hi) GRID_BAR(); } while (0)
#define PH_BEGIN(k) asm volatile("; ===PHASE " #k); const Ctx X = make_ctx(ldsb); ArgP ap = ap0; asm volatile("" : "+s"(ap)); InTab in = (InTab)ap; unsigned char* const ws = ap->ws; (void)in; (void)ws; (void)X
#define WSF(off) ((float*)(ws + (off)))
#define WSB(off) ((bf16*)(ws + (off)))
#define MODV(l, j, k) (WSF(WS_MOD) + (size_t)(l) * NMOD + ((j) * 3 + (k)) * DM)
#define GAIN(l, i) (in[4] + ((l) * 6 + (i)) * DM)
#define GEMM_SWIGLU(mi) do { pg8::Gemm g{WSB(WS_H), WSB(WS_WFIN) + (size_t)(mi) * 2 * DFF * DM, M, 2 * DFF, DM, DM, 0}; pg8::StaticOrder S; S.init(M, 2 * DFF, X.G, (int)blockIdx.x); \
        pg8::EpiSwiglu E{WSB(WS_ACT), DFF}; pg8::gemm_phase<pg8::EpiSwiglu, pg8::StaticOrder, true>(X.lds + RING_OFF, g, S, E); } while (0)
#define GEMM_F32(Aop, Wt, Kdim) do { pg8::Gemm g{Aop, Wt, M, DM, Kdim, Kdim, 0}; pg8::StaticOrder S; S.init(M, DM, X.G, (int)blockIdx.x); \
        pg8::EpiF32 E{WSF(WS_Y), DM}; pg8::gemm_phase<pg8::EpiF32, pg8::StaticOrder, false>(X.lds + RING_OFF, g, S, E); } while (0)
#define NORM(xin_, y_, xout_, h1_, h2_, wgt_, gpost_, gate_, gpre1_, scale1_, shift1_, gpre2_, scale2_, shift2_) do { \
        NormArgs a{xin_, y_, xout_, h1_, h2_, wgt_, gpost_, gate_, gpre1_, scale1_, shift1_, gpre2_, scale2_, shift2_}; norm_phase(X, a); } while (0)

    if (IN(0)) { PH_BEGIN(0); p0_prologue(X, in, ws); } SEAM(0);
    if (IN(1)) { PH_BEGIN(1); p1_modreduce(X, WSF(WS_MODP), in[3], in[18], WSF(WS_MOD), in[11], in[13], in[14], WSF(WS_GC)); } SEAM(1);
    if (IN(2)) { PH_BEGIN(2); NORM(in[0], nullptr, nullptr, WSB(WS_H), nullptr, 0.f, nullptr, nullptr, GAIN(0, 0), MODV(0, 0, 1), MODV(0, 0, 0), nullptr, nullptr, nullptr); } SEAM(2);
    if (IN(3)) { PH_BEGIN(3); GEMM_SWIGLU(0); } SEAM(3);
    if (IN(4)) { PH_BEGIN(4); GEMM_F32(WSB(WS_ACT), WSB(WS_WFOUT) + (size_t)0 * DM * DFF, DFF); } SEAM(4);
    if (IN(5)) { PH_BEGIN(5); NORM(in[0], WSF(WS_Y), WSF(WS_XS), WSB(WS_H), nullptr, 0.5f, GAIN(0, 1), MODV(0, 0, 2), GAIN(0, 2), MODV(0, 1, 1), MODV(0, 1, 0), nullptr, nullptr, nullptr); } SEAM(5);
    if (IN(6)) { PH_BEGIN(6); pg8::Gemm g{WSB(WS_H), WSB(WS_WLIN), M, 2 * DM, DM, DM, 0}; pg8::StaticOrder S; S.init(M, 2 * DM, X.G, (int)blockIdx.x);
        pg8::EpiLruIn E{WSB(WS_YG), WSB(WS_XR), DM, DM / 256}; pg8::gemm_phase<pg8::EpiLruIn, pg8::StaticOrder, true>(X.lds + RING_OFF, g, S, E); } SEAM(6);
    if (IN(7)) { PH_BEGIN(7); conv_phase(X, WSB(WS_XR), in[8], in[9], WSB(WS_XRC)); } SEAM(7);
    if (IN(8)) { PH_BEGIN(8); int kdim = LRUB; asm volatile("" : "+s"(kdim));
        pg8::Gemm g{WSB(WS_XRC), WSB(WS_WG), M, 2 * DM, kdim, DM, LRUB}; pg8::StaticOrder S; S.init(M, 2 * DM, X.G, (int)blockIdx.x);
        pg8::EpiGates E{WSB(WS_XRC), WSF(WS_A), WSF(WS_U), DM, WSF(WS_GC)}; pg8::gemm_phase<pg8::EpiGates, pg8::StaticOrder, true>(X.lds + RING_OFF, g, S, E); } SEAM(8);
    if (IN(9)) { PH_BEGIN(9); scan_a_phase(X, WSF(WS_A), WSF(WS_U), WSF(WS_AGP), WSF(WS_AGH), WSF(WS_SAGP), WSF(WS_SAGH)); } SEAM(9);
    if (IN(10)) { PH_BEGIN(10); scan_b_phase(X, WSF(WS_A), WSF(WS_U), WSF(WS_AGP), WSF(WS_AGH), WSF(WS_SAGP), WSF(WS_SAGH), WSB(WS_YG), WSB(WS_HG)); } SEAM(10);
    if (IN(11)) { PH_BEGIN(11); GEMM_F32(WSB(WS_HG), WSB(WS_WLOUT), DM); } SEAM(11);
    if (IN(12)) { PH_BEGIN(12); NORM(WSF(WS_XS), WSF(WS_Y), WSF(WS_XS), WSB(WS_H), nullptr, 1.0f, GAIN(0, 3), MODV(0, 1, 2), GAIN(0, 4), MODV(0, 2, 1), MODV(0, 2, 0), nullptr, nullptr, nullptr); } SEAM(12);
    if (IN(13)) { PH_BEGIN(13); GEMM_SWIGLU(1); } SEAM(13);
    if (IN(14)) { PH_BEGIN(14); GEMM_F32(WSB(WS_ACT), WSB(WS_WFOUT) + (size_t)1 * DM * DFF, DFF); } SEAM(14);
    if (IN(15)) { PH_BEGIN(15); NORM(WSF(WS_XS), WSF(WS_Y), WSF(WS_XS), WSB(WS_H), WSB(WS_HKV), 0.5f, GAIN(0, 5), MODV(0, 2, 2), GAIN(1, 0), MODV(1, 0, 1), MODV(1, 0, 0),
                                  in[16], WSF(WS_MOD) + 2 * NMOD + DM, WSF(WS_MOD) + 2 * NMOD); } SEAM(15);
    if (IN(16)) { PH_BEGIN(16); { pg8::Gemm g{WSB(WS_HKV), WSB(WS_WKV), M, 2 * DM, DM, DM, 0}; pg8::StaticOrder S; S.init(M, 2 * DM, X.G, (int)blockIdx.x);
          pg8::EpiBf16 E{WSB(WS_K), DM, DM, (size_t)(WS_V - WS_K) / 2}; pg8::gemm_phase<pg8::EpiBf16, pg8::StaticOrder, true>(X.lds + RING_OFF, g, S, E); }
        GEMM_SWIGLU(2); } SEAM(16);
    if (IN(17)) { PH_BEGIN(17); GEMM_F32(WSB(WS_ACT), WSB(WS_WFOUT) + (size_t)2 * DM * DFF, DFF); } SEAM(17);
    if (IN(18)) { PH_BEGIN(18); NORM(WSF(WS_XS), WSF(WS_Y), WSF(WS_XS), WSB(WS_H), nullptr, 0.5f, GAIN(1, 1), MODV(1, 0, 2), GAIN(1, 2), MODV(1, 1, 1), MODV(1, 1, 0), nullptr, nullptr, nullptr); } SEAM(18);
    if (IN(19)) { PH_BEGIN(19); pg8::Gemm g{WSB(WS_H), WSB(WS_WQ), M, DM, DM, DM, 0}; pg8::StaticOrder S; S.init(M, DM, X.G, (int)blockIdx.x);
        pg8::EpiBf16 E{WSB(WS_Q), DM, 0, 0}; pg8::gemm_phase<pg8::EpiBf16, pg8::StaticOrder, false>(X.lds + RING_OFF, g, S, E); } SEAM(19);
    if (IN(20)) { PH_BEGIN(20); attn_phase(X, WSB(WS_Q), WSB(WS_K), WSB(WS_V), WSB(WS_OC), (char*)lds + RING_OFF); } SEAM(20);
    if (IN(21)) { PH_BEGIN(21); headnorm_phase(X, WSB(WS_OC), in[21], in[22], WSB(WS_ON)); } SEAM(21);
    if (IN(22)) { PH_BEGIN(22); GEMM_F32(WSB(WS_ON), WSB(WS_WO), DM); } SEAM(22);
    if (IN(23)) { PH_BEGIN(23); NORM(WSF(WS_XS), WSF(WS_Y), WSF(WS_XS), WSB(WS_H), nullptr, 1.0f, GAIN(1, 3), MODV(1, 1, 2), GAIN(1, 4), MODV(1, 2, 1), MODV(1, 2, 0), nullptr, nullptr, nullptr); } SEAM(23);
    if (IN(24)) { PH_BEGIN(24); GEMM_SWIGLU(3); } SEAM(24);
    if (IN(25)) { PH_BEGIN(25); GEMM_F32(WSB(WS_ACT), WSB(WS_WFOUT) + (size_t)3 * DM * DFF, DFF); } SEAM(25);
    if (IN(26)) { PH_BEGIN(26); NORM(WSF(WS_XS), WSF(WS_Y), ap->out, nullptr, nullptr, 0.5f, GAIN(1, 5), MODV(1, 2, 2), nullptr, nullptr, nullptr, nullptr, nullptr, nullptr); }
#undef IN
#undef SEAM
#undef GRID_BAR
}

extern "C" void kernel_launch(void* const* d_in, const int* in_sizes, int n_in, void* d_out, int out_size, void* d_ws, size_t ws_size, hipStream_t stream) {
    static int grid = 0;
    if (grid == 0) {
        if (n_in != 24 || in_sizes[0] != M * DM || out_size != M * DM || ws_size < WS_END) { fprintf(stderr, "kernel_launch: unexpected shapes (n_in %d, in0 %d, out %d, ws %zu)\n", n_in, n_in > 0 ? in_sizes[0] : -1, out_size, ws_size); grid = -1; return; }
        int dev = 0, cus = 0, per_cu = 0;
        if (hipGetDevice(&dev) != hipSuccess || hipDeviceGetAttribute(&cus, hipDeviceAttributeMultiprocessorCount, dev) != hipSuccess) { fprintf(stderr, "kernel_launch: device query failed\n"); grid = -1; return; }
        if (hipFuncSetAttribute((const void*)trunk_fwd, hipFuncAttributeMaxDynamicSharedMemorySize, LDS_BYTES) != hipSuccess) { fprintf(stderr, "kernel_launch: hipFuncSetAttribute failed\n"); grid = -1; return; }
        if (hipOccupancyMaxActiveBlocksPerMultiprocessor(&per_cu, (const void*)trunk_fwd, NWAVES * 64, LDS_BYTES) != hipSuccess || per_cu < 1) { fprintf(stderr, "kernel_launch: occupancy query reports %d workgroups per CU\n", per_cu); }
        (void)hipGetLastError();
        grid = cus;
    }
    if (grid < 0) return;
    if (hipMemsetAsync((char*)d_ws + WS_CTL, 0, CTL_ZERO_BYTES, stream) != hipSuccess) { fprintf(stderr, "kernel_launch: hipMemsetAsync failed\n"); return; }
    Args a{};
    for (int i = 0; i < 24; ++i) a.in[i] = (const float*)d_in[i];
    a.out = (float*)d_out; a.ws = (unsigned char*)d_ws;
#if MK_PER_PHASE
    for (int p = 0; p <= MK_STOP_AFTER; ++p) { a.ph_lo = p; a.ph_hi = p + 1; hipLaunchKernelGGL(trunk_fwd, dim3(grid), dim3(NWAVES * 64), LDS_BYTES, stream, a); }
#else
    a.ph_lo = 0; a.ph_hi = MK_STOP_AFTER + 1;
    hipLaunchKernelGGL(trunk_fwd, dim3(grid), dim3(NWAVES * 64), LDS_BYTES, stream, a);
#endif
    const hipError_t le = hipPeekAtLastError();
    if (le != hipSuccess) fprintf(stderr, "kernel_launch: launch failed: %s\n", hipGetErrorName(le));
}
```

Measured before the change: 3.546 ms.

## Fuse residual RMSNorm into GEMM epilogues with XCD-hierarchical barriers and packed gates

Output-projection GEMMs now compute the row sum of squares in the epilogue and exchange partial sums across column tiles through workspace slots and a new XCD-hierarchical barrier. The residual update and the next pre-norm are then applied in place, which removes separate NORM phases and their grid barriers (27 phases become 21). The RG-LRU gate epilogue packs the log-decay and input into one bf16 pair buffer instead of two fp32 arrays, cutting scan traffic at some cost in precision. The weight-B layout is changed to a tiled K-block order, and scheduler helpers are force-inlined. The fused norm path only runs when the grid is exactly 256 workgroups and otherwise falls back to the old split path.

```diff
diff --git a/kernel.hip b/kernel.hip
--- a/kernel.hip
+++ b/kernel.hip
@@ -3,6 +3,119 @@
 #include <cstdio>
 #include <cstdint>
 #define MK_PER_PHASE 0
+constexpr int NWAVES = 8;
+constexpr int NPH = 21;
+#ifndef MK_PER_PHASE
+#define MK_PER_PHASE 0
+#endif
+#ifndef MK_STOP_AFTER
+#define MK_STOP_AFTER (NPH - 1)
+#endif
+
+constexpr int BATCH = 2, SEQ = 4096, DM = 2048, M = BATCH * SEQ, DFF = 6144, NMOD = 18432, NMODT = 2 * NMOD + 4096;
+constexpr int NH = 8, VD = 256, LRUB = 256;
+constexpr float NORM_EPS = 1e-6f;
+constexpr float LAM_INIT = 0.35550906759096315f;
+
+constexpr size_t MiB = 1u << 20;
+constexpr size_t WS_CTL = 0, CTL_ZERO_BYTES = 1 * MiB;
+constexpr size_t WS_MODP = 2 * MiB, WS_MOD = 8 * MiB, WS_AGP = 9 * MiB, WS_AGH = 11 * MiB, WS_SAGP = 13 * MiB, WS_SAGH = 14 * MiB, WS_GC = 15 * MiB;
+constexpr size_t WS_WG = 16 * MiB, WS_WLIN = 18 * MiB, WS_WLOUT = 34 * MiB, WS_WKV = 42 * MiB, WS_WQ = 58 * MiB, WS_WO = 66 * MiB;
+constexpr size_t WS_WFIN = 74 * MiB, WS_WFOUT = 266 * MiB;
+constexpr size_t WS_XS = 362 * MiB, WS_Y = 426 * MiB, WS_H = 490 * MiB, WS_HKV = 522 * MiB, WS_ACT = 554 * MiB;
+constexpr size_t WS_YG = 650 * MiB, WS_XR = 682 * MiB, WS_XRC = 714 * MiB, WS_A = 746 * MiB, WS_U = 810 * MiB, WS_HG = 874 * MiB;
+constexpr size_t WS_Q = 906 * MiB, WS_K = 938 * MiB, WS_V = 970 * MiB, WS_OC = 1002 * MiB, WS_ON = 1066 * MiB, WS_XSLOT = 1098 * MiB, WS_END = 1102 * MiB;
+constexpr int CW_BAR = 4096, CW_XCNT = 16384;
+
+constexpr int RING_OFF = 0, RING_BYTES = 131072;
+constexpr int LDSCTL_OFF = RING_BYTES, MISC_OFF = LDSCTL_OFF + 320;
+constexpr int LDS_BYTES = 147456;
+
+#define GAS __attribute__((address_space(1)))
+#define LAS __attribute__((address_space(3)))
+typedef unsigned short bf16;
+typedef unsigned v4u __attribute__((ext_vector_type(4)));
+typedef unsigned v2u __attribute__((ext_vector_type(2)));
+typedef float f32x4 __attribute__((ext_vector_type(4)));
+#define LDS_WAIT() asm volatile("s_waitcnt lgkmcnt(0)" ::: "memory")
+#define VM_WAIT() asm volatile("s_waitcnt vmcnt(0)" ::: "memory")
+__device__ __forceinline__ unsigned f2bf(float f) { unsigned u = __builtin_bit_cast(unsigned, f); return (u + 0x7fffu + ((u >> 16) & 1u)) >> 16; }
+__device__ __forceinline__ unsigned pk2(float lo, float hi) { return f2bf(lo) | (f2bf(hi) << 16); }
+__device__ __forceinline__ float bflo(unsigned w) { return __uint_as_float(w << 16); }
+__device__ __forceinline__ float bfhi(unsigned w) { return __uint_as_float(w & 0xffff0000u); }
+__device__ __forceinline__ float wave_sum(float v) {
+#pragma unroll
+    for (int o = 1; o < 64; o <<= 1) v += __shfl_xor(v, o);
+    return v;
+}
+__device__ __forceinline__ float silu_f(float v) { return v / (1.0f + __expf(-v)); }
+#define XB_TMO      128
+#define XB_XCNT(j)  (256  + 64 * (j))
+#define XB_XSUB(j)  (1280 + 64 * (j))
+#define XB_XGEN(j)  (2304 + 64 * (j))
+#define XB_TOP      3328
+#define XB_TOPGEN   3392
+#define XCD_BAR_WORDS 3456
+#define XB_SPIN_CAP (1u << 18)
+
+__device__ __forceinline__ unsigned xb_ld(unsigned* p)              { return __hip_atomic_load(p, __ATOMIC_RELAXED, __HIP_MEMORY_SCOPE_AGENT); }
+__device__ __forceinline__ unsigned xb_add(unsigned* p, unsigned v) { return __hip_atomic_fetch_add(p, v, __ATOMIC_RELAXED, __HIP_MEMORY_SCOPE_AGENT); }
+__device__ __forceinline__ unsigned xb_xcc_id() { return (unsigned)__builtin_amdgcn_s_getreg((3 << 11) | 20) & 0xFu; }
+#define XB_SPIN(cond, bar) do { unsigned _sp = 0; while (cond) { __builtin_amdgcn_s_sleep(1); \
+    if ((++_sp & 255u) == 0u) { if (xb_ld(&(bar)[XB_TMO])) break; if (_sp > XB_SPIN_CAP) { atomicAdd(&(bar)[XB_TMO], 1u); break; } } } } while (0)
+
+struct XcdBarrier {
+    unsigned* bar; unsigned x;
+    volatile LAS unsigned* st;
+};
+
+__device__ __forceinline__ XcdBarrier xcd_barrier_post(unsigned* bar, volatile LAS unsigned* st) {
+    XcdBarrier b; b.bar = bar; b.x = xb_xcc_id(); b.st = st;
+    if (threadIdx.x == 0) (void)xb_add(&bar[XB_XCNT(b.x)], 1u);
+    return b;
+}
+__device__ __forceinline__ void xcd_barrier_complete(unsigned* bar, unsigned x, unsigned& nloc, unsigned& nx) {
+    const unsigned G = gridDim.x * gridDim.y * gridDim.z;
+    unsigned sum, cnt, mine, sp = 0u;
+    for (;;) {
+        sum = 0u; cnt = 0u; mine = 0u;
+#pragma unroll
+        for (unsigned j = 0; j < 16; ++j) { const unsigned c = xb_ld(&bar[XB_XCNT(j)]); sum += c; cnt += (c > 0u) ? 1u : 0u; mine = (j == x) ? c : mine; }
+        if (sum == G) break;
+        __builtin_amdgcn_s_sleep(1);
+        if ((++sp & 255u) == 0u) { if (xb_ld(&bar[XB_TMO])) break; if (sp > XB_SPIN_CAP) { atomicAdd(&bar[XB_TMO], 1u); break; } }
+    }
+    nloc = mine > 0u ? mine : 1u; nx = cnt > 0u ? cnt : 1u;
+}
+
+__device__ __forceinline__ void xcd_barrier(const XcdBarrier& b) {
+    asm volatile("s_waitcnt vmcnt(0)" ::: "memory");
+    __syncthreads();
+    if (threadIdx.x == 0) {
+        unsigned* bar = b.bar;
+        __builtin_amdgcn_s_waitcnt(0);
+        unsigned nloc = b.st[0], nx = b.st[1];
+        if (nloc == 0u) { xcd_barrier_complete(bar, b.x, nloc, nx); b.st[0] = nloc; b.st[1] = nx; }
+        const unsigned old = xb_add(&bar[XB_XSUB(b.x)], 1u);
+        const unsigned gen = old / nloc;
+        if (old + 1u == (gen + 1u) * nloc) {
+            __builtin_amdgcn_fence(__ATOMIC_RELEASE, "agent");
+            asm volatile("s_waitcnt vmcnt(0)" ::: "memory");
+            const unsigned og = xb_add(&bar[XB_TOP], 1u);
+            const unsigned tg = og / nx;
+            if (og + 1u == (tg + 1u) * nx) xb_add(&bar[XB_TOPGEN], 1u);
+            else XB_SPIN(xb_ld(&bar[XB_TOPGEN]) == tg, bar);
+            __builtin_amdgcn_fence(__ATOMIC_ACQUIRE, "agent");
+            xb_add(&bar[XB_XGEN(b.x)], 1u);
+            asm volatile("s_waitcnt vmcnt(0)" ::: "memory");
+        } else {
+            XB_SPIN(xb_ld(&bar[XB_XGEN(b.x)]) == gen, bar);
+            __builtin_amdgcn_fence(__ATOMIC_ACQUIRE, "agent");
+            asm volatile("s_waitcnt vmcnt(0)" ::: "memory");
+        }
+    }
+    __syncthreads();
+}
 namespace pg8 {
 #define PG8_LAS __attribute__((address_space(3)))
 typedef unsigned short bf16_t;
@@ -21,8 +134,8 @@
 
 struct StaticOrder {
     int nM, nN, nwg, G, c;
-    __host__ __device__ void init(int M, int N, int G_, int c_) { nM = M / BM; nN = N / BM; nwg = nM * nN; G = G_; c = c_; }
-    __host__ __device__ bool next(int i, Unit& u) const {
+    __host__ __device__ __forceinline__ void init(int M, int N, int G_, int c_) { nM = M / BM; nN = N / BM; nwg = nM * nN; G = G_; c = c_; }
+    __host__ __device__ __forceinline__ bool next(int i, Unit& u) const {
         const long L = (long)i * G + c; if (L >= nwg) return false;
         int wgid = (int)L; { const int q = nwg / NXCD, r = nwg % NXCD, xcd = wgid % NXCD, off = wgid / NXCD; wgid = (xcd < r ? xcd * (q + 1) : r * (q + 1) + (xcd - r) * q) + off; }
         const int nig = WGM * nN, gid = wgid / nig, fm = gid * WGM, gsz = (nM - fm) < WGM ? (nM - fm) : WGM;
@@ -115,7 +228,7 @@
 }
 struct EpiGates {
     static constexpr bool PERM = true, AFTER_DRAIN = false;
-    const bf16_t* X; float* Aout; float* Uout; int ldc; const float* gc;
+    const bf16_t* X; unsigned* AU; int ldc; const float* gc;
     __device__ __forceinline__ void operator()(const f32x4 (&acc)[2][2][4][2], const Unit& u, int wr, int wc, int fr, int fq) const {
         const int row0 = u.pm * BM + wr * 64 + fr, ch0 = (u.pn >> 1) * BM + (u.pn & 1) * HALF + wc * 32 + 8 * fq;
 #pragma unroll
@@ -128,11 +241,123 @@
                     const f32x2 xw = *(const f32x2*)(X + off);
                     const unsigned w0 = __float_as_uint(xw.x), w1 = __float_as_uint(xw.y);
                     const f32x4 xv = {bf_lo(w0), bf_hi(w0), bf_lo(w1), bf_hi(w1)};
-                    f32x4 av, uv;
+                    u32x4 pw;
 #pragma unroll
                     for (int e = 0; e < 4; ++e) { const float r = sigmoidf_(acc[ai][0][m][n][e] + ba[e]), ig = sigmoidf_(acc[ai][1][m][n][e] + bx[e]), la = -sp8[e] * r;
-                        av[e] = __builtin_amdgcn_exp2f(1.4426950408889634f * la); uv[e] = __builtin_sqrtf(neg_expm1_(2.0f * la)) * (ig * xv[e]); }
-                    *(f32x4*)(Aout + off) = av; *(f32x4*)(Uout + off) = uv; asm volatile("" ::: "memory"); }
+                        pw[e] = cvt_pk_bf16(1.4426950408889634f * la, __builtin_sqrtf(neg_expm1_(2.0f * la)) * (ig * xv[e])); }
+                    *(u32x4*)(AU + off) = pw; asm volatile("" ::: "memory"); }
+        }
+    }
+};
+struct RowStats {
+    float* slots; XcdBarrier bar;
+    __device__ __forceinline__ void run(const f32x4 (&v)[2][2][4][2], const Unit& u, int wr, int wc, int fr, int fq, PG8_LAS unsigned char* lds, int wid, int lane) const {
+        PG8_LAS float* P = (PG8_LAS float*)lds;
+        PG8_LAS float* S = (PG8_LAS float*)(lds + 4096);
+#pragma unroll
+        for (int ai = 0; ai < 2; ++ai)
+#pragma unroll
+            for (int m = 0; m < 4; ++m) {
+                float s = 0.f;
+#pragma unroll
+                for (int bj = 0; bj < 2; ++bj)
+#pragma unroll
+                    for (int n = 0; n < 2; ++n) { const f32x4 x = v[ai][bj][m][n]; s += (x[0] * x[0] + x[1] * x[1]) + (x[2] * x[2] + x[3] * x[3]); }
+                s += __shfl_xor(s, 16); s += __shfl_xor(s, 32);
+                if (fq == 0) P[(ai * HALF + wr * 64 + m * 16 + fr) * 4 + wc] = s;
+            }
+        asm volatile("s_waitcnt lgkmcnt(0)" ::: "memory"); __builtin_amdgcn_s_barrier(); asm volatile("" ::: "memory");
+        const int row = wid * 32 + (lane & 31);
+        if (lane < 32) slots[(size_t)(u.pm * BM + row) * 8 + u.pn] = (P[row * 4 + 0] + P[row * 4 + 1]) + (P[row * 4 + 2] + P[row * 4 + 3]);
+        xcd_barrier(bar);
+        if (lane < 32) {
+            const f32x4 s0 = *(const f32x4*)(slots + (size_t)(u.pm * BM + row) * 8), s1 = *(const f32x4*)(slots + (size_t)(u.pm * BM + row) * 8 + 4);
+            const float tot = ((s0[0] + s0[1]) + (s0[2] + s0[3])) + ((s1[0] + s1[1]) + (s1[2] + s1[3]));
+            S[row] = 1.0f / __builtin_sqrtf(tot * (1.0f / 2048.0f) + 1e-6f);
+        }
+        asm volatile("s_waitcnt vmcnt(0) lgkmcnt(0)" ::: "memory"); __builtin_amdgcn_s_barrier(); asm volatile("" ::: "memory");
+    }
+};
+struct EpiNorm {
+    static constexpr bool PERM = false, AFTER_DRAIN = true;
+    const float* xin; float* xout; bf16_t* h1; bf16_t* h2; float wgt;
+    const float *gpost, *gate, *gpre1, *scale1, *shift1, *gpre2, *scale2, *shift2;
+    RowStats st1, st2;
+    __device__ __forceinline__ void fused(f32x4 (&acc)[2][2][4][2], const Unit& u, int wr, int wc, int fr, int fq, PG8_LAS unsigned char* lds, int wid, int lane) const {
+        const PG8_LAS float* S = (const PG8_LAS float*)(lds + 4096);
+        const int col0 = u.pn * BM + wc * 32 + 4 * fq;
+        f32x4 pre[4][2][2];
+#pragma unroll
+        for (int m = 0; m < 4; ++m) { const size_t off = (size_t)(u.pm * BM + wr * 64 + m * 16 + fr) * 2048 + col0;
+#pragma unroll
+            for (int bj = 0; bj < 2; ++bj)
+#pragma unroll
+                for (int n = 0; n < 2; ++n) pre[m][bj][n] = *(const f32x4*)(xin + off + bj * HALF + n * 16); }
+        st1.run(acc, u, wr, wc, fr, fq, lds, wid, lane);
+        {
+            f32x4 ca[2][2];
+#pragma unroll
+            for (int bj = 0; bj < 2; ++bj)
+#pragma unroll
+                for (int n = 0; n < 2; ++n) ca[bj][n] = *(const f32x4*)(gate + col0 + bj * HALF + n * 16) * *(const f32x4*)(gpost + col0 + bj * HALF + n * 16) * wgt;
+#pragma unroll
+            for (int ai = 0; ai < 2; ++ai)
+#pragma unroll
+                for (int m = 0; m < 4; ++m) { const int r = ai * HALF + wr * 64 + m * 16 + fr; const float rs = S[r]; const size_t off = (size_t)(u.pm * BM + r) * 2048 + col0;
+#pragma unroll
+                    for (int bj = 0; bj < 2; ++bj)
+#pragma unroll
+                        for (int n = 0; n < 2; ++n) { const f32x4 bs = ai == 0 ? pre[m][bj][n] : *(const f32x4*)(xin + off + bj * HALF + n * 16); acc[ai][bj][m][n] = bs + ca[bj][n] * (acc[ai][bj][m][n] * rs); }
+                    asm volatile("" : "+v"(acc[ai][0][m][0]), "+v"(acc[ai][0][m][1]), "+v"(acc[ai][1][m][0]), "+v"(acc[ai][1][m][1]));
+                    if (m & 1) asm volatile("" ::: "memory"); }
+        }
+        if (h1 == nullptr && h2 == nullptr) {
+#pragma unroll
+            for (int ai = 0; ai < 2; ++ai)
+#pragma unroll
+                for (int m = 0; m < 4; ++m) { const int r = ai * HALF + wr * 64 + m * 16 + fr; const size_t off = (size_t)(u.pm * BM + r) * 2048 + col0;
+#pragma unroll
+                    for (int bj = 0; bj < 2; ++bj)
+#pragma unroll
+                        for (int n = 0; n < 2; ++n) *(f32x4*)(xout + off + bj * HALF + n * 16) = acc[ai][bj][m][n]; }
+            return;
+        }
+        st2.run(acc, u, wr, wc, fr, fq, lds, wid, lane);
+        typedef unsigned u32x2v __attribute__((ext_vector_type(2)));
+        {
+            f32x4 cb[2][2], cc[2][2];
+#pragma unroll
+            for (int bj = 0; bj < 2; ++bj)
+#pragma unroll
+                for (int n = 0; n < 2; ++n) { cb[bj][n] = *(const f32x4*)(gpre1 + col0 + bj * HALF + n * 16) * (*(const f32x4*)(scale1 + col0 + bj * HALF + n * 16) + 1.0f); cc[bj][n] = *(const f32x4*)(shift1 + col0 + bj * HALF + n * 16); }
+#pragma unroll
+            for (int ai = 0; ai < 2; ++ai)
+#pragma unroll
+                for (int m = 0; m < 4; ++m) { const int r = ai * HALF + wr * 64 + m * 16 + fr; const float rs = S[r]; const size_t off = (size_t)(u.pm * BM + r) * 2048 + col0;
+#pragma unroll
+                    for (int bj = 0; bj < 2; ++bj)
+#pragma unroll
+                        for (int n = 0; n < 2; ++n) { const f32x4 x1 = acc[ai][bj][m][n]; *(f32x4*)(xout + off + bj * HALF + n * 16) = x1;
+                            const f32x4 o = (x1 * rs) * cb[bj][n] + cc[bj][n]; u32x2v w; w.x = cvt_pk_bf16(o[0], o[1]); w.y = cvt_pk_bf16(o[2], o[3]);
+                            *(u32x2v*)(h1 + off + bj * HALF + n * 16) = w; }
+                    asm volatile("" ::: "memory"); }
+        }
+        if (h2 != nullptr) {
+            f32x4 cb[2][2], cc[2][2];
+#pragma unroll
+            for (int bj = 0; bj < 2; ++bj)
+#pragma unroll
+                for (int n = 0; n < 2; ++n) { cb[bj][n] = *(const f32x4*)(gpre2 + col0 + bj * HALF + n * 16) * (*(const f32x4*)(scale2 + col0 + bj * HALF + n * 16) + 1.0f); cc[bj][n] = *(const f32x4*)(shift2 + col0 + bj * HALF + n * 16); }
+#pragma unroll
+            for (int ai = 0; ai < 2; ++ai)
+#pragma unroll
+                for (int m = 0; m < 4; ++m) { const int r = ai * HALF + wr * 64 + m * 16 + fr; const float rs = S[r]; const size_t off = (size_t)(u.pm * BM + r) * 2048 + col0;
+#pragma unroll
+                    for (int bj = 0; bj < 2; ++bj)
+#pragma unroll
+                        for (int n = 0; n < 2; ++n) { const f32x4 o = (acc[ai][bj][m][n] * rs) * cb[bj][n] + cc[bj][n]; u32x2v w; w.x = cvt_pk_bf16(o[0], o[1]); w.y = cvt_pk_bf16(o[2], o[3]);
+                            *(u32x2v*)(h2 + off + bj * HALF + n * 16) = w; }
+                    asm volatile("" ::: "memory"); }
         }
     }
 };
@@ -143,10 +368,10 @@
     unsigned voffA[2], voffB[2];
 #pragma unroll
     for (int i = 0; i < 2; ++i) { int R, C; stage_rc(tid * 16 + i * 8192, R, C); const int Rb = Epi::PERM ? ((R & ~31) + perm32(R & 31)) : R;
-        voffA[i] = (unsigned)(R * lda + C) * 2u; voffB[i] = (unsigned)(Rb * K + C) * 2u; }
-    const size_t kstep = (size_t)(BK * 2);
-    const size_t hstepA = (size_t)HALF * lda * 2, hstepB = (size_t)HALF * K * 2;
-    const size_t tstepA = 2 * hstepA, tstepB = 2 * hstepB;
+        voffA[i] = (unsigned)(R * lda + C) * 2u; voffB[i] = (unsigned)(Rb * BK + C) * 2u; }
+    const size_t kstep = (size_t)(BK * 2), kstepB = (size_t)BM * BK * 2;
+    const size_t hstepA = (size_t)HALF * lda * 2, hstepB = (size_t)HALF * BK * 2;
+    const size_t tstepA = 2 * hstepA, tstepB = (size_t)BM * K * 2;
     const unsigned ldsw = (unsigned)wid * 1024u;
     const int aoff = lds_byte(wr * 64 + fr, fq * 8), boff = lds_byte(wc * 32 + fr, fq * 8);
 #define PG8_SA(b, h) (((b) * 2 + (h)) * HTB)
@@ -180,7 +405,7 @@
     PG8_STAGE(PG8_SB(0, 0), cB, voffB); PG8_STAGE(PG8_SB(0, 1), cB + hstepB, voffB); PG8_STAGE(PG8_SA(0, 0), cA, voffA); PG8_STAGE(PG8_SA(0, 1), cA + hstepA, voffA);
     if (wr == 1) PG8_BAR;
     PG8_WAIT_V(2); PG8_BAR;
-    PG8_STAGE(PG8_SB(1, 0), cB + kstep, voffB); PG8_STAGE(PG8_SA(1, 0), cA + kstep, voffA); PG8_STAGE(PG8_SB(1, 1), cB + hstepB + kstep, voffB);
+    PG8_STAGE(PG8_SB(1, 0), cB + kstepB, voffB); PG8_STAGE(PG8_SA(1, 0), cA + kstep, voffA); PG8_STAGE(PG8_SB(1, 1), cB + hstepB + kstepB, voffB);
     PG8_WAIT_V(6); PG8_BAR;
     for (;;) {
         const bool has_next = S.next(ui + 1, nxt);
@@ -188,8 +413,8 @@
         for (int t = 0; t < nt; t += 2) {
             const bool last = (t == nt - 2);
             const char* a1 = cA + (size_t)(t + 1) * kstep;
-            const char* a2 = last ? nA : cA + (size_t)(t + 2) * kstep; const char* b2 = last ? nB : cB + (size_t)(t + 2) * kstep;
-            const char* a3 = a2 + kstep; const char* b3 = b2 + kstep;
+            const char* a2 = last ? nA : cA + (size_t)(t + 2) * kstep; const char* b2 = last ? nB : cB + (size_t)(t + 2) * kstepB;
+            const char* a3 = a2 + kstep; const char* b3 = b2 + kstepB;
             if (last && has_next) S.a_ready(nxt);
             PG8_LDB(B0, 0, 0); PG8_LDB(B1, 0, 1); PG8_SCHED; PG8_LDA(At, 0, 0); PG8_STAGE(PG8_SA(1, 1), a1 + hstepA, voffA);
             PG8_WAIT_V(8); PG8_WAIT_L(0); PG8_BAR; PG8_MMA(0, 0, At, B0); PG8_MMA(0, 1, At, B1); PG8_BAR; PG8_SCHED;
@@ -201,7 +426,7 @@
             PG8_WAIT_V(8); PG8_WAIT_L(0); PG8_BAR; PG8_MMA(1, 0, At, B0); PG8_MMA(1, 1, At, B1); PG8_BAR; PG8_SCHED;
         }
         if constexpr (ALIGN_EPI) { if (wr == 0) PG8_BAR; }
-        E(acc, cur, wr, wc, fr, fq); S.done(cur);
+        if constexpr (!Epi::AFTER_DRAIN) { E(acc, cur, wr, wc, fr, fq); S.done(cur); }
         if (!has_next) break;
 #pragma unroll
         for (int a = 0; a < 2; ++a)
@@ -217,6 +442,7 @@
     PG8_WAIT_V(0);
     if constexpr (!ALIGN_EPI) { if (wr == 0) PG8_BAR; }
     PG8_BAR;
+    if constexpr (Epi::AFTER_DRAIN) { E.fused(acc, cur, wr, wc, fr, fq, lds, wid, lane); S.done(cur); }
 #undef PG8_SA
 #undef PG8_SB
 #undef PG8_STAGE
@@ -459,119 +685,6 @@
 #undef SWRITE_KF
 #undef SWRITE_VF
 }
-constexpr int NWAVES = 8;
-constexpr int NPH = 27;
-#ifndef MK_PER_PHASE
-#define MK_PER_PHASE 0
-#endif
-#ifndef MK_STOP_AFTER
-#define MK_STOP_AFTER (NPH - 1)
-#endif
-
-constexpr int BATCH = 2, SEQ = 4096, DM = 2048, M = BATCH * SEQ, DFF = 6144, NMOD = 18432, NMODT = 2 * NMOD + 4096;
-constexpr int NH = 8, VD = 256, LRUB = 256;
-constexpr float NORM_EPS = 1e-6f;
-constexpr float LAM_INIT = 0.35550906759096315f;
-
-constexpr size_t MiB = 1u << 20;
-constexpr size_t WS_CTL = 0, CTL_ZERO_BYTES = 1 * MiB;
-constexpr size_t WS_MODP = 2 * MiB, WS_MOD = 8 * MiB, WS_AGP = 9 * MiB, WS_AGH = 11 * MiB, WS_SAGP = 13 * MiB, WS_SAGH = 14 * MiB, WS_GC = 15 * MiB;
-constexpr size_t WS_WG = 16 * MiB, WS_WLIN = 18 * MiB, WS_WLOUT = 34 * MiB, WS_WKV = 42 * MiB, WS_WQ = 58 * MiB, WS_WO = 66 * MiB;
-constexpr size_t WS_WFIN = 74 * MiB, WS_WFOUT = 266 * MiB;
-constexpr size_t WS_XS = 362 * MiB, WS_Y = 426 * MiB, WS_H = 490 * MiB, WS_HKV = 522 * MiB, WS_ACT = 554 * MiB;
-constexpr size_t WS_YG = 650 * MiB, WS_XR = 682 * MiB, WS_XRC = 714 * MiB, WS_A = 746 * MiB, WS_U = 810 * MiB, WS_HG = 874 * MiB;
-constexpr size_t WS_Q = 906 * MiB, WS_K = 938 * MiB, WS_V = 970 * MiB, WS_OC = 1002 * MiB, WS_ON = 1066 * MiB, WS_END = 1098 * MiB;
-constexpr int CW_BAR = 4096;
-
-constexpr int RING_OFF = 0, RING_BYTES = 131072;
-constexpr int LDSCTL_OFF = RING_BYTES, MISC_OFF = LDSCTL_OFF + 320;
-constexpr int LDS_BYTES = 147456;
-
-#define GAS __attribute__((address_space(1)))
-#define LAS __attribute__((address_space(3)))
-typedef unsigned short bf16;
-typedef unsigned v4u __attribute__((ext_vector_type(4)));
-typedef unsigned v2u __attribute__((ext_vector_type(2)));
-typedef float f32x4 __attribute__((ext_vector_type(4)));
-#define LDS_WAIT() asm volatile("s_waitcnt lgkmcnt(0)" ::: "memory")
-#define VM_WAIT() asm volatile("s_waitcnt vmcnt(0)" ::: "memory")
-__device__ __forceinline__ unsigned f2bf(float f) { unsigned u = __builtin_bit_cast(unsigned, f); return (u + 0x7fffu + ((u >> 16) & 1u)) >> 16; }
-__device__ __forceinline__ unsigned pk2(float lo, float hi) { return f2bf(lo) | (f2bf(hi) << 16); }
-__device__ __forceinline__ float bflo(unsigned w) { return __uint_as_float(w << 16); }
-__device__ __forceinline__ float bfhi(unsigned w) { return __uint_as_float(w & 0xffff0000u); }
-__device__ __forceinline__ float wave_sum(float v) {
-#pragma unroll
-    for (int o = 1; o < 64; o <<= 1) v += __shfl_xor(v, o);
-    return v;
-}
-__device__ __forceinline__ float silu_f(float v) { return v / (1.0f + __expf(-v)); }
-#define XB_TMO      128
-#define XB_XCNT(j)  (256  + 64 * (j))
-#define XB_XSUB(j)  (1280 + 64 * (j))
-#define XB_XGEN(j)  (2304 + 64 * (j))
-#define XB_TOP      3328
-#define XB_TOPGEN   3392
-#define XCD_BAR_WORDS 3456
-#define XB_SPIN_CAP (1u << 18)
-
-__device__ __forceinline__ unsigned xb_ld(unsigned* p)              { return __hip_atomic_load(p, __ATOMIC_RELAXED, __HIP_MEMORY_SCOPE_AGENT); }
-__device__ __forceinline__ unsigned xb_add(unsigned* p, unsigned v) { return __hip_atomic_fetch_add(p, v, __ATOMIC_RELAXED, __HIP_MEMORY_SCOPE_AGENT); }
-__device__ __forceinline__ unsigned xb_xcc_id() { return (unsigned)__builtin_amdgcn_s_getreg((3 << 11) | 20) & 0xFu; }
-#define XB_SPIN(cond, bar) do { unsigned _sp = 0; while (cond) { __builtin_amdgcn_s_sleep(1); \
-    if ((++_sp & 255u) == 0u) { if (xb_ld(&(bar)[XB_TMO])) break; if (_sp > XB_SPIN_CAP) { atomicAdd(&(bar)[XB_TMO], 1u); break; } } } } while (0)
-
-struct XcdBarrier {
-    unsigned* bar; unsigned x;
-    volatile LAS unsigned* st;
-};
-
-__device__ __forceinline__ XcdBarrier xcd_barrier_post(unsigned* bar, volatile LAS unsigned* st) {
-    XcdBarrier b; b.bar = bar; b.x = xb_xcc_id(); b.st = st;
-    if (threadIdx.x == 0) (void)xb_add(&bar[XB_XCNT(b.x)], 1u);
-    return b;
-}
-__device__ __forceinline__ void xcd_barrier_complete(unsigned* bar, unsigned x, unsigned& nloc, unsigned& nx) {
-    const unsigned G = gridDim.x * gridDim.y * gridDim.z;
-    unsigned sum, cnt, mine, sp = 0u;
-    for (;;) {
-        sum = 0u; cnt = 0u; mine = 0u;
-#pragma unroll
-        for (unsigned j = 0; j < 16; ++j) { const unsigned c = xb_ld(&bar[XB_XCNT(j)]); sum += c; cnt += (c > 0u) ? 1u : 0u; mine = (j == x) ? c : mine; }
-        if (sum == G) break;
-        __builtin_amdgcn_s_sleep(1);
-        if ((++sp & 255u) == 0u) { if (xb_ld(&bar[XB_TMO])) break; if (sp > XB_SPIN_CAP) { atomicAdd(&bar[XB_TMO], 1u); break; } }
-    }
-    nloc = mine > 0u ? mine : 1u; nx = cnt > 0u ? cnt : 1u;
-}
-
-__device__ __forceinline__ void xcd_barrier(const XcdBarrier& b) {
-    asm volatile("s_waitcnt vmcnt(0)" ::: "memory");
-    __syncthreads();
-    if (threadIdx.x == 0) {
-        unsigned* bar = b.bar;
-        __builtin_amdgcn_s_waitcnt(0);
-        unsigned nloc = b.st[0], nx = b.st[1];
-        if (nloc == 0u) { xcd_barrier_complete(bar, b.x, nloc, nx); b.st[0] = nloc; b.st[1] = nx; }
-        const unsigned old = xb_add(&bar[XB_XSUB(b.x)], 1u);
-        const unsigned gen = old / nloc;
-        if (old + 1u == (gen + 1u) * nloc) {
-            __builtin_amdgcn_fence(__ATOMIC_RELEASE, "agent");
-            asm volatile("s_waitcnt vmcnt(0)" ::: "memory");
-            const unsigned og = xb_add(&bar[XB_TOP], 1u);
-            const unsigned tg = og / nx;
-            if (og + 1u == (tg + 1u) * nx) xb_add(&bar[XB_TOPGEN], 1u);
-            else XB_SPIN(xb_ld(&bar[XB_TOPGEN]) == tg, bar);
-            __builtin_amdgcn_fence(__ATOMIC_ACQUIRE, "agent");
-            xb_add(&bar[XB_XGEN(b.x)], 1u);
-            asm volatile("s_waitcnt vmcnt(0)" ::: "memory");
-        } else {
-            XB_SPIN(xb_ld(&bar[XB_XGEN(b.x)]) == gen, bar);
-            __builtin_amdgcn_fence(__ATOMIC_ACQUIRE, "agent");
-            asm volatile("s_waitcnt vmcnt(0)" ::: "memory");
-        }
-    }
-    __syncthreads();
-}
 struct Ctx {
     LAS unsigned char* lds;
     int tid, lane, wave, G, vcu, gw, NGW;
@@ -579,13 +692,13 @@
 
 __device__ __forceinline__ void transpose_item(const float* W, int ldw, int k0, int n0, bf16* WT, int Kdst, int dst_row0, LAS float* scr, int lane) {
 #pragma unroll 8
-    for (int i = 0; i < 32; ++i) { const int kk = 2 * i + (lane >> 5); scr[kk * 33 + (lane & 31)] = W[(size_t)(k0 + kk) * ldw + n0 + (lane & 31)]; }
+    for (int i = 0; i < 32; ++i) { const int kk = 2 * i + (lane >> 5); scr[kk * 33 + (lane & 31)] = __builtin_nontemporal_load(W + (size_t)(k0 + kk) * ldw + n0 + (lane & 31)); }
     LDS_WAIT(); asm volatile("" ::: "memory");
     const int c = lane & 7;
 #pragma unroll
     for (int j = 0; j < 4; ++j) { const int n = (lane >> 3) + 8 * j; const LAS float* s = scr + (8 * c) * 33 + n;
         v4u o; o.x = pk2(s[0 * 33], s[1 * 33]); o.y = pk2(s[2 * 33], s[3 * 33]); o.z = pk2(s[4 * 33], s[5 * 33]); o.w = pk2(s[6 * 33], s[7 * 33]);
-        *(GAS v4u*)(WT + (size_t)(dst_row0 + n) * Kdst + k0 + 8 * c) = o; }
+        *(GAS v4u*)(WT + (((size_t)(dst_row0 >> 8) * (Kdst >> 6) + (k0 >> 6)) * 256 + (dst_row0 & 255) + n) * 64 + 8 * c) = o; }
     LDS_WAIT(); asm volatile("" ::: "memory");
 }
 typedef const float* const __attribute__((address_space(4)))* InTab;
@@ -612,7 +725,7 @@
             for (int hh = 0; hh < 2; ++hh) {
 #pragma unroll 16
                 for (int kk = 0; kk < 64; ++kk) {
-                    const f32x4 w = *(const GAS f32x4*)(wp + (size_t)(hh * 64 + kk) * ldw);
+                    const f32x4 w = __builtin_nontemporal_load((const GAS f32x4*)(wp + (size_t)(hh * 64 + kk) * ldw));
                     const float s0 = __uint_as_float(__builtin_amdgcn_readlane(__float_as_uint(ca[0][hh]), kk));
                     const float s1 = __uint_as_float(__builtin_amdgcn_readlane(__float_as_uint(ca[1][hh]), kk));
                     acc0 += w * s0; acc1 += w * s1; }
@@ -621,29 +734,36 @@
             *(GAS f32x4*)((float*)(ws + WS_MODP) + (size_t)(kc * 2 + 1) * NMODT + cg * 256 + 4 * X.lane) = acc1;
             continue; }
         r -= I_MOD;
-        if (r < 4 * I_FIN) {
-            const int mi = r / I_FIN, q = r % I_FIN; constexpr int nblk = 2 * DFF / 32; const int kb = q / nblk, nb = q % nblk, n0 = 32 * nb;
+        if (r < 3 * I_FOUT) { const int mi = 1 + r / I_FOUT, q = r % I_FOUT; constexpr int nblk = DM / 32; const int kb = q / nblk, nb = q % nblk;
+            transpose_item(in[6] + (size_t)mi * DFF * DM, DM, 64 * kb, 32 * nb, (bf16*)(ws + WS_WFOUT) + (size_t)mi * DM * DFF, DFF, 32 * nb, scr, X.lane); continue; }
+        r -= 3 * I_FOUT;
+        if (r < 3 * I_FIN) {
+            const int mi = 1 + r / I_FIN, q = r % I_FIN; constexpr int nblk = 2 * DFF / 32; const int kb = q / nblk, nb = q % nblk, n0 = 32 * nb;
             const int nn = n0 < DFF ? n0 : n0 - DFF; const int drow = (nn >> 7) * 256 + (n0 < DFF ? 0 : 128) + (nn & 127);
             transpose_item(in[5] + (size_t)mi * DM * 2 * DFF, 2 * DFF, 64 * kb, n0, (bf16*)(ws + WS_WFIN) + (size_t)mi * 2 * DFF * DM, DM, drow, scr, X.lane); continue; }
-        r -= 4 * I_FIN;
-        if (r < 4 * I_FOUT) { const int mi = r / I_FOUT, q = r % I_FOUT; constexpr int nblk = DM / 32; const int kb = q / nblk, nb = q % nblk;
-            transpose_item(in[6] + (size_t)mi * DFF * DM, DM, 64 * kb, 32 * nb, (bf16*)(ws + WS_WFOUT) + (size_t)mi * DM * DFF, DFF, 32 * nb, scr, X.lane); continue; }
-        r -= 4 * I_FOUT;
-        if (r < I_LIN) { constexpr int nblk = 2 * DM / 32; const int kb = r / nblk, nb = r % nblk;
-            transpose_item(in[7], 2 * DM, 64 * kb, 32 * nb, (bf16*)(ws + WS_WLIN), DM, 32 * nb, scr, X.lane); continue; }
-        r -= I_LIN;
+        r -= 3 * I_FIN;
+        if (r < I_SQ) { constexpr int nblk = DM / 32; const int kb = r / nblk, nb = r % nblk; transpose_item(in[23], DM, 64 * kb, 32 * nb, (bf16*)(ws + WS_WO), DM, 32 * nb, scr, X.lane); continue; }
+        r -= I_SQ;
+        if (r < I_SQ) { constexpr int nblk = DM / 32; const int kb = r / nblk, nb = r % nblk; transpose_item(in[20], DM, 64 * kb, 32 * nb, (bf16*)(ws + WS_WQ), DM, 32 * nb, scr, X.lane); continue; }
+        r -= I_SQ;
+        if (r < I_KV) { constexpr int nblk = 2 * DM / 32; const int kb = r / nblk, nb = r % nblk; transpose_item(in[19], 2 * DM, 64 * kb, 32 * nb, (bf16*)(ws + WS_WKV), DM, 32 * nb, scr, X.lane); continue; }
+        r -= I_KV;
+        if (r < I_SQ) { constexpr int nblk = DM / 32; const int kb = r / nblk, nb = r % nblk; transpose_item(in[15], DM, 64 * kb, 32 * nb, (bf16*)(ws + WS_WLOUT), DM, 32 * nb, scr, X.lane); continue; }
+        r -= I_SQ;
         if (r < I_G) { const int g = r >> 5, q = r & 31, head = g >> 1, which = g & 1, kb = q >> 3, nb = q & 7, n0 = 32 * nb;
             const float* W = (which ? in[12] : in[10]) + (size_t)head * LRUB * LRUB;
             const int drow = (head * 2 + (n0 >> 7)) * 256 + which * 128 + (n0 & 127);
             transpose_item(W, LRUB, 64 * kb, n0, (bf16*)(ws + WS_WG), LRUB, drow, scr, X.lane); continue; }
         r -= I_G;
-        if (r < I_SQ) { constexpr int nblk = DM / 32; const int kb = r / nblk, nb = r % nblk; transpose_item(in[15], DM, 64 * kb, 32 * nb, (bf16*)(ws + WS_WLOUT), DM, 32 * nb, scr, X.lane); continue; }
-        r -= I_SQ;
-        if (r < I_KV) { constexpr int nblk = 2 * DM / 32; const int kb = r / nblk, nb = r % nblk; transpose_item(in[19], 2 * DM, 64 * kb, 32 * nb, (bf16*)(ws + WS_WKV), DM, 32 * nb, scr, X.lane); continue; }
-        r -= I_KV;
-        if (r < I_SQ) { constexpr int nblk = DM / 32; const int kb = r / nblk, nb = r % nblk; transpose_item(in[20], DM, 64 * kb, 32 * nb, (bf16*)(ws + WS_WQ), DM, 32 * nb, scr, X.lane); continue; }
-        r -= I_SQ;
-        { constexpr int nblk = DM / 32; const int kb = r / nblk, nb = r % nblk; transpose_item(in[23], DM, 64 * kb, 32 * nb, (bf16*)(ws + WS_WO), DM, 32 * nb, scr, X.lane); }
+        if (r < I_LIN) { constexpr int nblk = 2 * DM / 32; const int kb = r / nblk, nb = r % nblk;
+            transpose_item(in[7], 2 * DM, 64 * kb, 32 * nb, (bf16*)(ws + WS_WLIN), DM, 32 * nb, scr, X.lane); continue; }
+        r -= I_LIN;
+        if (r < I_FOUT) { const int q = r; constexpr int nblk = DM / 32; const int kb = q / nblk, nb = q % nblk;
+            transpose_item(in[6], DM, 64 * kb, 32 * nb, (bf16*)(ws + WS_WFOUT), DFF, 32 * nb, scr, X.lane); continue; }
+        r -= I_FOUT;
+        { const int q = r; constexpr int nblk = 2 * DFF / 32; const int kb = q / nblk, nb = q % nblk, n0 = 32 * nb;
+            const int nn = n0 < DFF ? n0 : n0 - DFF; const int drow = (nn >> 7) * 256 + (n0 < DFF ? 0 : 128) + (nn & 127);
+            transpose_item(in[5], 2 * DFF, 64 * kb, n0, (bf16*)(ws + WS_WFIN), DM, drow, scr, X.lane); }
     }
 }
 __device__ __forceinline__ void p1_modreduce(const Ctx& X, const float* modp, const float* b_mod, const float* kv_b_mod, float* mod,
@@ -748,7 +868,7 @@
     }
 }
 
-__device__ __forceinline__ void scan_a_phase(const Ctx& X, const float* A, const float* U, float* agp, float* agh, float* sagp, float* sagh) {
+__device__ __forceinline__ void scan_a_phase(const Ctx& X, const unsigned* AU, float* agp, float* agh, float* sagp, float* sagh) {
     LAS float* Pl = (LAS float*)(X.lds + RING_OFF); LAS float* Hl = Pl + 8 * 256;
     for (int bi = blockIdx.x; bi < 256; bi += X.G) {
         const int b = bi >> 7, sc = (bi >> 3) & 15, cg = bi & 7, chunk = sc * 8 + X.wave, ch = cg * 256 + 4 * X.lane;
@@ -756,11 +876,12 @@
         f32x4 P = {1.f, 1.f, 1.f, 1.f}, H = {0.f, 0.f, 0.f, 0.f};
 #pragma unroll 1
         for (int tb = 0; tb < 4; ++tb) {
-            f32x4 av[8], uv[8];
-#pragma unroll
-            for (int i = 0; i < 8; ++i) { av[i] = *(const GAS f32x4*)(A + (row0 + tb * 8 + i) * DM + ch); uv[i] = *(const GAS f32x4*)(U + (row0 + tb * 8 + i) * DM + ch); }
-#pragma unroll
-            for (int i = 0; i < 8; ++i) { H = av[i] * H + uv[i]; P = P * av[i]; }
+            v4u wv[8];
+#pragma unroll
+            for (int i = 0; i < 8; ++i) wv[i] = *(const GAS v4u*)(AU + (row0 + tb * 8 + i) * DM + ch);
+#pragma unroll
+            for (int i = 0; i < 8; ++i) { const f32x4 a = {__builtin_amdgcn_exp2f(bflo(wv[i].x)), __builtin_amdgcn_exp2f(bflo(wv[i].y)), __builtin_amdgcn_exp2f(bflo(wv[i].z)), __builtin_amdgcn_exp2f(bflo(wv[i].w))};
+                const f32x4 u = {bfhi(wv[i].x), bfhi(wv[i].y), bfhi(wv[i].z), bfhi(wv[i].w)}; H = a * H + u; P = P * a; }
         }
         *(GAS f32x4*)(agp + ((size_t)b * 128 + chunk) * DM + ch) = P; *(GAS f32x4*)(agh + ((size_t)b * 128 + chunk) * DM + ch) = H;
         *(LAS f32x4*)(Pl + X.wave * 256 + 4 * X.lane) = P; *(LAS f32x4*)(Hl + X.wave * 256 + 4 * X.lane) = H;
@@ -772,7 +893,7 @@
         __syncthreads();
     }
 }
-__device__ __forceinline__ void scan_b_phase(const Ctx& X, const float* A, const float* U, const float* agp, const float* agh, const float* sagp, const float* sagh, const bf16* yg, bf16* hg) {
+__device__ __forceinline__ void scan_b_phase(const Ctx& X, const unsigned* AU, const float* agp, const float* agh, const float* sagp, const float* sagh, const bf16* yg, bf16* hg) {
     for (int bi = blockIdx.x; bi < 256; bi += X.G) {
         const int b = bi >> 7, sc = (bi >> 3) & 15, cg = bi & 7, chunk = sc * 8 + X.wave, ch = cg * 256 + 4 * X.lane;
         const size_t row0 = (size_t)b * SEQ + chunk * 32;
@@ -793,11 +914,12 @@
         }
 #pragma unroll 1
         for (int tb = 0; tb < 4; ++tb) {
-            f32x4 av[8], uv[8]; v2u gv[8];
-#pragma unroll
-            for (int i = 0; i < 8; ++i) { const size_t o = (row0 + tb * 8 + i) * DM + ch; av[i] = *(const GAS f32x4*)(A + o); uv[i] = *(const GAS f32x4*)(U + o); gv[i] = *(const GAS v2u*)(yg + o); }
-#pragma unroll
-            for (int i = 0; i < 8; ++i) { h = av[i] * h + uv[i];
+            v4u wv[8]; v2u gv[8];
+#pragma unroll
+            for (int i = 0; i < 8; ++i) { const size_t o = (row0 + tb * 8 + i) * DM + ch; wv[i] = *(const GAS v4u*)(AU + o); gv[i] = *(const GAS v2u*)(yg + o); }
+#pragma unroll
+            for (int i = 0; i < 8; ++i) { const f32x4 a = {__builtin_amdgcn_exp2f(bflo(wv[i].x)), __builtin_amdgcn_exp2f(bflo(wv[i].y)), __builtin_amdgcn_exp2f(bflo(wv[i].z)), __builtin_amdgcn_exp2f(bflo(wv[i].w))};
+                const f32x4 u = {bfhi(wv[i].x), bfhi(wv[i].y), bfhi(wv[i].z), bfhi(wv[i].w)}; h = a * h + u;
                 v2u o; o.x = pk2(h.x * bflo(gv[i].x), h.y * bfhi(gv[i].x)); o.y = pk2(h.z * bflo(gv[i].y), h.w * bfhi(gv[i].y));
                 *(GAS v2u*)(hg + (row0 + tb * 8 + i) * DM + ch) = o; }
         }
@@ -870,7 +992,7 @@
     ArgP ap0 = (ArgP)__builtin_amdgcn_kernarg_segment_ptr();
     for (int u = threadIdx.x; u < (LDS_BYTES - LDSCTL_OFF) / 4; u += NWAVES * 64) ((LAS unsigned*)(ldsb + LDSCTL_OFF))[u] = 0u;
     __syncthreads();
-    const int lo = ap0->ph_lo, hi = ap0->ph_hi;
+    const int lo = ap0->ph_lo; int hi = ap0->ph_hi;
     XcdBarrier bar; bar.bar = (unsigned*)(ap0->ws + WS_CTL) + CW_BAR; bar.x = 0; bar.st = nullptr;
     if (!MK_PER_PHASE) bar = xcd_barrier_post((unsigned*)(ap0->ws + WS_CTL) + CW_BAR, MISC + 8);
 #define GRID_BAR() do { if (!MK_PER_PHASE) xcd_barrier(bar); } while (0)
@@ -879,10 +1001,14 @@
 #endif
 #define IN(k) (((PH_MASK >> (k)) & 1u) && lo <= (k) && (k) < hi)
 #define SEAM(k) do { if (lo <= (k) + 1 && (k) + 1 < hi) GRID_BAR(); } while (0)
+#ifndef REP_MASK
+#define REP_MASK 0u
+#endif
+#define PHASE(k, ...) if (IN(k)) { PH_BEGIN(k); __VA_ARGS__ } if (((REP_MASK >> (k)) & 1u) && IN(k)) { GRID_BAR(); { PH_BEGIN(k); __VA_ARGS__ } } if ((k) + 1 < NPH) SEAM(k);
 #define PH_BEGIN(k) asm volatile("; ===PHASE " #k); const Ctx X = make_ctx(ldsb); ArgP ap = ap0; asm volatile("" : "+s"(ap)); InTab in = (InTab)ap; unsigned char* const ws = ap->ws; (void)in; (void)ws; (void)X
 #define WSF(off) ((float*)(ws + (off)))
 #define WSB(off) ((bf16*)(ws + (off)))
-#define MODV(l, j, k) (WSF(WS_MOD) + (size_t)(l) * NMOD + ((j) * 3 + (k)) * DM)
+#define MODV(l, j, k) ((const float*)WSF(WS_MOD) + (size_t)(l) * NMOD + ((j) * 3 + (k)) * DM)
 #define GAIN(l, i) (in[4] + ((l) * 6 + (i)) * DM)
 #define GEMM_SWIGLU(mi) do { pg8::Gemm g{WSB(WS_H), WSB(WS_WFIN) + (size_t)(mi) * 2 * DFF * DM, M, 2 * DFF, DM, DM, 0}; pg8::StaticOrder S; S.init(M, 2 * DFF, X.G, (int)blockIdx.x); \
         pg8::EpiSwiglu E{WSB(WS_ACT), DFF}; pg8::gemm_phase<pg8::EpiSwiglu, pg8::StaticOrder, true>(X.lds + RING_OFF, g, S, E); } while (0)
@@ -891,40 +1017,55 @@
 #define NORM(xin_, y_, xout_, h1_, h2_, wgt_, gpost_, gate_, gpre1_, scale1_, shift1_, gpre2_, scale2_, shift2_) do { \
         NormArgs a{xin_, y_, xout_, h1_, h2_, wgt_, gpost_, gate_, gpre1_, scale1_, shift1_, gpre2_, scale2_, shift2_}; norm_phase(X, a); } while (0)
 
-    if (IN(0)) { PH_BEGIN(0); p0_prologue(X, in, ws); } SEAM(0);
-    if (IN(1)) { PH_BEGIN(1); p1_modreduce(X, WSF(WS_MODP), in[3], in[18], WSF(WS_MOD), in[11], in[13], in[14], WSF(WS_GC)); } SEAM(1);
-    if (IN(2)) { PH_BEGIN(2); NORM(in[0], nullptr, nullptr, WSB(WS_H), nullptr, 0.f, nullptr, nullptr, GAIN(0, 0), MODV(0, 0, 1), MODV(0, 0, 0), nullptr, nullptr, nullptr); } SEAM(2);
-    if (IN(3)) { PH_BEGIN(3); GEMM_SWIGLU(0); } SEAM(3);
-    if (IN(4)) { PH_BEGIN(4); GEMM_F32(WSB(WS_ACT), WSB(WS_WFOUT) + (size_t)0 * DM * DFF, DFF); } SEAM(4);
-    if (IN(5)) { PH_BEGIN(5); NORM(in[0], WSF(WS_Y), WSF(WS_XS), WSB(WS_H), nullptr, 0.5f, GAIN(0, 1), MODV(0, 0, 2), GAIN(0, 2), MODV(0, 1, 1), MODV(0, 1, 0), nullptr, nullptr, nullptr); } SEAM(5);
-    if (IN(6)) { PH_BEGIN(6); pg8::Gemm g{WSB(WS_H), WSB(WS_WLIN), M, 2 * DM, DM, DM, 0}; pg8::StaticOrder S; S.init(M, 2 * DM, X.G, (int)blockIdx.x);
-        pg8::EpiLruIn E{WSB(WS_YG), WSB(WS_XR), DM, DM / 256}; pg8::gemm_phase<pg8::EpiLruIn, pg8::StaticOrder, true>(X.lds + RING_OFF, g, S, E); } SEAM(6);
-    if (IN(7)) { PH_BEGIN(7); conv_phase(X, WSB(WS_XR), in[8], in[9], WSB(WS_XRC)); } SEAM(7);
-    if (IN(8)) { PH_BEGIN(8); int kdim = LRUB; asm volatile("" : "+s"(kdim));
+#define OFFP(p_, bo_) ((p_) ? (p_) + (bo_) : nullptr)
+#define GEMM_NORM(bank, Aop, Wt, Kdim, xin_, xout_, h1_, h2_, wgt_, gpost_, gate_, gpre1_, scale1_, shift1_, gpre2_, scale2_, shift2_) do { \
+        if (X.G == 256) { pg8::Gemm g{Aop, Wt, M, DM, Kdim, Kdim, 0}; pg8::StaticOrder S; S.init(M, DM, X.G, (int)blockIdx.x); \
+            pg8::Unit u0; (void)S.next(0, u0); const size_t bo = (size_t)(u0.pm >> 4) * NMODT; \
+            pg8::RowStats s1{WSF(WS_XSLOT) + (size_t)(2 * (bank)) * 65536, bar}; \
+            pg8::RowStats s2{WSF(WS_XSLOT) + (size_t)(2 * (bank) + 1) * 65536, bar}; \
+            pg8::EpiNorm E{xin_, xout_, h1_, h2_, wgt_, gpost_, (gate_) + bo, gpre1_, OFFP(scale1_, bo), OFFP(shift1_, bo), gpre2_, OFFP(scale2_, bo), OFFP(shift2_, bo), s1, s2}; \
+            pg8::gemm_phase<pg8::EpiNorm, pg8::StaticOrder, false>(X.lds + RING_OFF, g, S, E); } \
+        else { GEMM_F32(Aop, Wt, Kdim); GRID_BAR(); NORM(xin_, WSF(WS_Y), xout_, h1_, h2_, wgt_, gpost_, gate_, gpre1_, scale1_, shift1_, gpre2_, scale2_, shift2_); } } while (0)
+#define NOF ((const float*)nullptr)
+#define NOB ((bf16*)nullptr)
+
+#ifdef PROBE_HI2
+    for (int pass = 0; pass < 2; ++pass) { if (pass == 1) { GRID_BAR(); hi = PROBE_HI2; }
+#endif
+    PHASE(0, p0_prologue(X, in, ws);)
+    PHASE(1, p1_modreduce(X, WSF(WS_MODP), in[3], in[18], WSF(WS_MOD), in[11], in[13], in[14], WSF(WS_GC));)
+    PHASE(2, NORM(in[0], NOF, (float*)nullptr, WSB(WS_H), NOB, 0.f, NOF, NOF, GAIN(0, 0), MODV(0, 0, 1), MODV(0, 0, 0), NOF, NOF, NOF);)
+    PHASE(3, GEMM_SWIGLU(0);)
+    PHASE(4, GEMM_NORM(0, WSB(WS_ACT), WSB(WS_WFOUT) + (size_t)0 * DM * DFF, DFF, in[0], WSF(WS_XS), WSB(WS_H), NOB, 0.5f, GAIN(0, 1), MODV(0, 0, 2), GAIN(0, 2), MODV(0, 1, 1), MODV(0, 1, 0), NOF, NOF, NOF);)
+    PHASE(5, pg8::Gemm g{WSB(WS_H), WSB(WS_WLIN), M, 2 * DM, DM, DM, 0}; pg8::StaticOrder S; S.init(M, 2 * DM, X.G, (int)blockIdx.x);
+        pg8::EpiLruIn E{WSB(WS_YG), WSB(WS_XR), DM, DM / 256}; pg8::gemm_phase<pg8::EpiLruIn, pg8::StaticOrder, true>(X.lds + RING_OFF, g, S, E);)
+    PHASE(6, conv_phase(X, WSB(WS_XR), in[8], in[9], WSB(WS_XRC));)
+    PHASE(7, int kdim = LRUB; asm volatile("" : "+s"(kdim));
         pg8::Gemm g{WSB(WS_XRC), WSB(WS_WG), M, 2 * DM, kdim, DM, LRUB}; pg8::StaticOrder S; S.init(M, 2 * DM, X.G, (int)blockIdx.x);
-        pg8::EpiGates E{WSB(WS_XRC), WSF(WS_A), WSF(WS_U), DM, WSF(WS_GC)}; pg8::gemm_phase<pg8::EpiGates, pg8::StaticOrder, true>(X.lds + RING_OFF, g, S, E); } SEAM(8);
-    if (IN(9)) { PH_BEGIN(9); scan_a_phase(X, WSF(WS_A), WSF(WS_U), WSF(WS_AGP), WSF(WS_AGH), WSF(WS_SAGP), WSF(WS_SAGH)); } SEAM(9);
-    if (IN(10)) { PH_BEGIN(10); scan_b_phase(X, WSF(WS_A), WSF(WS_U), WSF(WS_AGP), WSF(WS_AGH), WSF(WS_SAGP), WSF(WS_SAGH), WSB(WS_YG), WSB(WS_HG)); } SEAM(10);
-    if (IN(11)) { PH_BEGIN(11); GEMM_F32(WSB(WS_HG), WSB(WS_WLOUT), DM); } SEAM(11);
-    if (IN(12)) { PH_BEGIN(12); NORM(WSF(WS_XS), WSF(WS_Y), WSF(WS_XS), WSB(WS_H), nullptr, 1.0f, GAIN(0, 3), MODV(0, 1, 2), GAIN(0, 4), MODV(0, 2, 1), MODV(0, 2, 0), nullptr, nullptr, nullptr); } SEAM(12);
-    if (IN(13)) { PH_BEGIN(13); GEMM_SWIGLU(1); } SEAM(13);
-    if (IN(14)) { PH_BEGIN(14); GEMM_F32(WSB(WS_ACT), WSB(WS_WFOUT) + (size_t)1 * DM * DFF, DFF); } SEAM(14);
-    if (IN(15)) { PH_BEGIN(15); NORM(WSF(WS_XS), WSF(WS_Y), WSF(WS_XS), WSB(WS_H), WSB(WS_HKV), 0.5f, GAIN(0, 5), MODV(0, 2, 2), GAIN(1, 0), MODV(1, 0, 1), MODV(1, 0, 0),
-                                  in[16], WSF(WS_MOD) + 2 * NMOD + DM, WSF(WS_MOD) + 2 * NMOD); } SEAM(15);
-    if (IN(16)) { PH_BEGIN(16); { pg8::Gemm g{WSB(WS_HKV), WSB(WS_WKV), M, 2 * DM, DM, DM, 0}; pg8::StaticOrder S; S.init(M, 2 * DM, X.G, (int)blockIdx.x);
+        pg8::EpiGates E{WSB(WS_XRC), (unsigned*)(ws + WS_A), DM, WSF(WS_GC)}; pg8::gemm_phase<pg8::EpiGates, pg8::StaticOrder, true>(X.lds + RING_OFF, g, S, E);)
+    PHASE(8, scan_a_phase(X, (const unsigned*)(ws + WS_A), WSF(WS_AGP), WSF(WS_AGH), WSF(WS_SAGP), WSF(WS_SAGH));)
+    PHASE(9, scan_b_phase(X, (const unsigned*)(ws + WS_A), WSF(WS_AGP), WSF(WS_AGH), WSF(WS_SAGP), WSF(WS_SAGH), WSB(WS_YG), WSB(WS_HG));)
+    PHASE(10, GEMM_NORM(1, WSB(WS_HG), WSB(WS_WLOUT), DM, WSF(WS_XS), WSF(WS_XS), WSB(WS_H), NOB, 1.0f, GAIN(0, 3), MODV(0, 1, 2), GAIN(0, 4), MODV(0, 2, 1), MODV(0, 2, 0), NOF, NOF, NOF);)
+    PHASE(11, GEMM_SWIGLU(1);)
+    PHASE(12, GEMM_NORM(2, WSB(WS_ACT), WSB(WS_WFOUT) + (size_t)1 * DM * DFF, DFF, WSF(WS_XS), WSF(WS_XS), WSB(WS_H), WSB(WS_HKV), 0.5f, GAIN(0, 5), MODV(0, 2, 2), GAIN(1, 0), MODV(1, 0, 1), MODV(1, 0, 0),
+                        in[16], WSF(WS_MOD) + 2 * NMOD + DM, WSF(WS_MOD) + 2 * NMOD);)
+    PHASE(13, { pg8::Gemm g{WSB(WS_HKV), WSB(WS_WKV), M, 2 * DM, DM, DM, 0}; pg8::StaticOrder S; S.init(M, 2 * DM, X.G, (int)blockIdx.x);
           pg8::EpiBf16 E{WSB(WS_K), DM, DM, (size_t)(WS_V - WS_K) / 2}; pg8::gemm_phase<pg8::EpiBf16, pg8::StaticOrder, true>(X.lds + RING_OFF, g, S, E); }
-        GEMM_SWIGLU(2); } SEAM(16);
-    if (IN(17)) { PH_BEGIN(17); GEMM_F32(WSB(WS_ACT), WSB(WS_WFOUT) + (size_t)2 * DM * DFF, DFF); } SEAM(17);
-    if (IN(18)) { PH_BEGIN(18); NORM(WSF(WS_XS), WSF(WS_Y), WSF(WS_XS), WSB(WS_H), nullptr, 0.5f, GAIN(1, 1), MODV(1, 0, 2), GAIN(1, 2), MODV(1, 1, 1), MODV(1, 1, 0), nullptr, nullptr, nullptr); } SEAM(18);
-    if (IN(19)) { PH_BEGIN(19); pg8::Gemm g{WSB(WS_H), WSB(WS_WQ), M, DM, DM, DM, 0}; pg8::StaticOrder S; S.init(M, DM, X.G, (int)blockIdx.x);
-        pg8::EpiBf16 E{WSB(WS_Q), DM, 0, 0}; pg8::gemm_phase<pg8::EpiBf16, pg8::StaticOrder, false>(X.lds + RING_OFF, g, S, E); } SEAM(19);
-    if (IN(20)) { PH_BEGIN(20); attn_phase(X, WSB(WS_Q), WSB(WS_K), WSB(WS_V), WSB(WS_OC), (char*)lds + RING_OFF); } SEAM(20);
-    if (IN(21)) { PH_BEGIN(21); headnorm_phase(X, WSB(WS_OC), in[21], in[22], WSB(WS_ON)); } SEAM(21);
-    if (IN(22)) { PH_BEGIN(22); GEMM_F32(WSB(WS_ON), WSB(WS_WO), DM); } SEAM(22);
-    if (IN(23)) { PH_BEGIN(23); NORM(WSF(WS_XS), WSF(WS_Y), WSF(WS_XS), WSB(WS_H), nullptr, 1.0f, GAIN(1, 3), MODV(1, 1, 2), GAIN(1, 4), MODV(1, 2, 1), MODV(1, 2, 0), nullptr, nullptr, nullptr); } SEAM(23);
-    if (IN(24)) { PH_BEGIN(24); GEMM_SWIGLU(3); } SEAM(24);
-    if (IN(25)) { PH_BEGIN(25); GEMM_F32(WSB(WS_ACT), WSB(WS_WFOUT) + (size_t)3 * DM * DFF, DFF); } SEAM(25);
-    if (IN(26)) { PH_BEGIN(26); NORM(WSF(WS_XS), WSF(WS_Y), ap->out, nullptr, nullptr, 0.5f, GAIN(1, 5), MODV(1, 2, 2), nullptr, nullptr, nullptr, nullptr, nullptr, nullptr); }
+        GEMM_SWIGLU(2);)
+    PHASE(14, GEMM_NORM(3, WSB(WS_ACT), WSB(WS_WFOUT) + (size_t)2 * DM * DFF, DFF, WSF(WS_XS), WSF(WS_XS), WSB(WS_H), NOB, 0.5f, GAIN(1, 1), MODV(1, 0, 2), GAIN(1, 2), MODV(1, 1, 1), MODV(1, 1, 0), NOF, NOF, NOF);)
+    PHASE(15, pg8::Gemm g{WSB(WS_H), WSB(WS_WQ), M, DM, DM, DM, 0}; pg8::StaticOrder S; S.init(M, DM, X.G, (int)blockIdx.x);
+        pg8::EpiBf16 E{WSB(WS_Q), DM, 0, 0}; pg8::gemm_phase<pg8::EpiBf16, pg8::StaticOrder, false>(X.lds + RING_OFF, g, S, E);)
+    PHASE(16, attn_phase(X, WSB(WS_Q), WSB(WS_K), WSB(WS_V), WSB(WS_OC), (char*)lds + RING_OFF);)
+    PHASE(17, headnorm_phase(X, WSB(WS_OC), in[21], in[22], WSB(WS_ON));)
+    PHASE(18, GEMM_NORM(4, WSB(WS_ON), WSB(WS_WO), DM, WSF(WS_XS), WSF(WS_XS), WSB(WS_H), NOB, 1.0f, GAIN(1, 3), MODV(1, 1, 2), GAIN(1, 4), MODV(1, 2, 1), MODV(1, 2, 0), NOF, NOF, NOF);)
+    PHASE(19, GEMM_SWIGLU(3);)
+    PHASE(20, GEMM_NORM(5, WSB(WS_ACT), WSB(WS_WFOUT) + (size_t)3 * DM * DFF, DFF, WSF(WS_XS), ap->out, NOB, NOB, 0.5f, GAIN(1, 5), MODV(1, 2, 2), NOF, NOF, NOF, NOF, NOF, NOF);)
+#ifdef PROBE_HI2
+    }
+#endif
+#ifdef PROBE_EXTRA_BARRIERS
+    for (int eb = 0; eb < PROBE_EXTRA_BARRIERS; ++eb) GRID_BAR();
+#endif
 #undef IN
 #undef SEAM
 #undef GRID_BAR
```

Result: faster. 3.385 ms (-4.6%).
